# Performance work log

Hardware: AMD Instinct MI355X
Metric: run time of the kernel (lower is better)

## Reference

```python
"""Hybrid bidirectional encoder block (DEPTH layers, parallel head groups).

Per layer:
  mixing sub-layer: adaLN-modulated pre-RMSNorm -> ONE combined input projection whose
  columns are partitioned into [Fourier group | query heads | key heads | value heads].
  Fourier group: 8 channel groups of 64; real part of the 2-D DFT over (positions, group
  channels) followed by a per-group linear map (FNet style).
  Attention group: 8 query heads / 2 kv heads (GQA), QK RMS-norm, windowed (+-128 tokens)
  attention in banded 128-query blocks, T5 relative-position bias (table shared by all
  layers) and a learned per-head sink logit.
  Head-group outputs are concatenated -> ONE output projection -> adaLN gate -> residual.
  channel sub-layer: adaLN-modulated pre-RMSNorm -> expert-choice routed SwiGLU MoE
  (16 experts, each picks its top-C tokens of its own sequence, C = 2*SEQ/16) -> adaLN gate
  -> residual.

Inputs: x (BATCH, SEQ, D_MODEL), c (BATCH, D_MODEL), parameters stacked over DEPTH except
the shared relative-bias table (N_BUCKETS, N_Q_HEADS).
Output: (BATCH, SEQ, D_MODEL).
"""
import math
import jax, jax.numpy as jnp
from jax import lax

D_MODEL = 1024
BATCH = 32
SEQ = 2048
DEPTH = 1

HEAD_DIM = 64
MIX_WIDTH = D_MODEL
ATTN_WIDTH = MIX_WIDTH // 2
FOURIER_WIDTH = MIX_WIDTH - ATTN_WIDTH
N_FOURIER_GROUPS = FOURIER_WIDTH // HEAD_DIM
N_Q_HEADS = ATTN_WIDTH // HEAD_DIM
Q_PER_KV = 4
N_KV_HEADS = N_Q_HEADS // Q_PER_KV
KV_WIDTH = N_KV_HEADS * HEAD_DIM
IN_PROJ_WIDTH = FOURIER_WIDTH + ATTN_WIDTH + 2 * KV_WIDTH
WINDOW = 128
BLOCK = 128
N_BUCKETS = 32
MAX_DISTANCE = 128
N_EXPERTS = 16
CAPACITY_FACTOR = 2
D_EXPERT = 1024
N_ADA = 6
EPS = 1e-6


def rmsnorm(x, g):
    xf = x.astype(jnp.float32)
    y = xf * lax.rsqrt(jnp.mean(xf * xf, axis=-1, keepdims=True) + EPS)
    return (y * g.astype(jnp.float32)).astype(x.dtype)


def t5_bucket(rel):
    """Bidirectional T5 bucket of rel = key_pos - query_pos (int32)."""
    half = N_BUCKETS // 2
    max_exact = half // 2
    ret = jnp.where(rel > 0, half, 0)
    n = jnp.abs(rel)
    nf = jnp.maximum(n, 1).astype(jnp.float32)
    large = max_exact + (jnp.log(nf / max_exact) / math.log(MAX_DISTANCE / max_exact)
                         * (half - max_exact)).astype(jnp.int32)
    large = jnp.minimum(large, half - 1)
    return ret + jnp.where(n < max_exact, n, large)


def fourier_mix(u, w_f, b_f):
    B, S, _ = u.shape
    ug = u.reshape(B, S, N_FOURIER_GROUPS, HEAD_DIM).astype(jnp.float32)
    mixed = jnp.fft.fft2(ug, axes=(1, 3), norm="ortho").real.astype(u.dtype)
    y = jnp.einsum('bsgc,gcd->bsgd', mixed, w_f) + b_f
    return y.reshape(B, S, FOURIER_WIDTH)


def windowed_gqa(q, k, v, rel_bias, sink):
    B, S = q.shape[:2]
    nb = S // BLOCK
    span = BLOCK + 2 * WINDOW
    pad = ((0, 0), (WINDOW, WINDOW), (0, 0), (0, 0))
    kp = jnp.pad(k, pad)
    vp = jnp.pad(v, pad)
    rel = jnp.arange(span)[None, :] - WINDOW - jnp.arange(BLOCK)[:, None]
    bias = rel_bias[t5_bucket(rel)].astype(jnp.float32)
    bias = bias.transpose(2, 0, 1).reshape(N_KV_HEADS, Q_PER_KV, BLOCK, span)
    band = jnp.abs(rel) <= WINDOW
    sink_l = sink.astype(jnp.float32).reshape(N_KV_HEADS, Q_PER_KV, 1, 1)
    scale = HEAD_DIM ** -0.5

    def one_block(i):
        start = i * BLOCK
        qb = lax.dynamic_slice_in_dim(q, start, BLOCK, axis=1)
        kb = lax.dynamic_slice_in_dim(kp, start, span, axis=1)
        vb = lax.dynamic_slice_in_dim(vp, start, span, axis=1)
        kpos = start - WINDOW + jnp.arange(span)
        valid = band & ((kpos >= 0) & (kpos < S))[None, :]
        logits = jnp.einsum('bqkrd,bjkd->bkrqj', qb, kb).astype(jnp.float32) * scale + bias
        logits = jnp.where(valid, logits, -jnp.inf)
        m = jnp.maximum(jnp.max(logits, axis=-1, keepdims=True), sink_l)
        p = jnp.exp(logits - m)
        denom = jnp.sum(p, axis=-1, keepdims=True) + jnp.exp(sink_l - m)
        return jnp.einsum('bkrqj,bjkd->bqkrd', (p / denom).astype(vb.dtype), vb)

    outs = lax.map(one_block, jnp.arange(nb))
    return outs.transpose(1, 0, 2, 3, 4, 5).reshape(B, S, ATTN_WIDTH)


def expert_choice_moe(h, w_router, w_gate, w_up, w_down):
    B, S, D = h.shape
    cap = CAPACITY_FACTOR * S // N_EXPERTS
    aff = jax.nn.softmax(jnp.einsum('bsd,de->bse', h, w_router).astype(jnp.float32), axis=-1)
    g, idx = lax.top_k(aff.transpose(0, 2, 1), cap)
    xin = jax.vmap(lambda hb, ib: hb[ib])(h, idx)
    a = jnp.einsum('becd,edf->becf', xin, w_gate)
    u = jnp.einsum('becd,edf->becf', xin, w_up)
    y = jnp.einsum('becf,efd->becd', jax.nn.silu(a) * u, w_down)
    y = y * g[..., None].astype(y.dtype)
    return jax.vmap(lambda yb, ib: jnp.zeros((S, D), yb.dtype)
                    .at[ib.reshape(-1)].add(yb.reshape(-1, D)))(y, idx)


def setup_inputs(seed: int = 0) -> dict:
    key = jax.random.key(seed)
    ks = jax.random.split(key, 18)
    f32 = jnp.float32
    nrm = lambda k, shape, s: jax.random.normal(k, shape, f32) * s
    L, D = DEPTH, D_MODEL
    return {
        "x": nrm(ks[0], (BATCH, SEQ, D), 1.0),
        "c": nrm(ks[1], (BATCH, D), 1.0),
        "rel_bias": nrm(ks[2], (N_BUCKETS, N_Q_HEADS), 0.5),
        "w_ada": nrm(ks[3], (L, D, N_ADA * D), 0.5 * D ** -0.5),
        "b_ada": nrm(ks[4], (L, N_ADA * D), 0.02),
        "norm_mix_g": 1.0 + nrm(ks[5], (L, D), 0.02),
        "norm_ffn_g": 1.0 + nrm(ks[6], (L, D), 0.02),
        "w_in": nrm(ks[7], (L, D, IN_PROJ_WIDTH), D ** -0.5),
        "w_fourier": nrm(ks[8], (L, N_FOURIER_GROUPS, HEAD_DIM, HEAD_DIM), HEAD_DIM ** -0.5),
        "b_fourier": nrm(ks[9], (L, N_FOURIER_GROUPS, HEAD_DIM), 0.02),
        "q_norm_g": 1.0 + nrm(ks[10], (L, HEAD_DIM), 0.02),
        "k_norm_g": 1.0 + nrm(ks[11], (L, HEAD_DIM), 0.02),
        "sink": nrm(ks[12], (L, N_Q_HEADS), 1.0),
        "w_out": nrm(ks[13], (L, MIX_WIDTH, D), MIX_WIDTH ** -0.5),
        "w_router": nrm(ks[14], (L, D, N_EXPERTS), D ** -0.5),
        "w_gate": nrm(ks[15], (L, N_EXPERTS, D, D_EXPERT), D ** -0.5),
        "w_up": nrm(ks[16], (L, N_EXPERTS, D, D_EXPERT), D ** -0.5),
        "w_down": nrm(ks[17], (L, N_EXPERTS, D_EXPERT, D), D_EXPERT ** -0.5),
    }


def reference(x, c, rel_bias, w_ada, b_ada, norm_mix_g, norm_ffn_g, w_in, w_fourier,
              b_fourier, q_norm_g, k_norm_g, sink, w_out, w_router, w_gate, w_up, w_down):
    B, S, _ = x.shape
    split_cols = [FOURIER_WIDTH, FOURIER_WIDTH + ATTN_WIDTH, FOURIER_WIDTH + ATTN_WIDTH + KV_WIDTH]
    c_act = jax.nn.silu(c)
    for l in range(DEPTH):
        mod = jnp.einsum('bd,de->be', c_act, w_ada[l]) + b_ada[l]
        sh1, sc1, g1, sh2, sc2, g2 = [m[:, None, :] for m in jnp.split(mod, N_ADA, axis=-1)]

        h = rmsnorm(x, norm_mix_g[l]) * (1.0 + sc1) + sh1
        proj = jnp.einsum('bsd,de->bse', h, w_in[l])
        u_f, q, k, v = jnp.split(proj, split_cols, axis=-1)
        q = rmsnorm(q.reshape(B, S, N_KV_HEADS, Q_PER_KV, HEAD_DIM), q_norm_g[l])
        k = rmsnorm(k.reshape(B, S, N_KV_HEADS, HEAD_DIM), k_norm_g[l])
        v = v.reshape(B, S, N_KV_HEADS, HEAD_DIM)
        y_f = fourier_mix(u_f, w_fourier[l], b_fourier[l])
        y_a = windowed_gqa(q, k, v, rel_bias, sink[l])
        mixed = jnp.einsum('bse,ed->bsd', jnp.concatenate([y_f, y_a], axis=-1), w_out[l])
        x = x + g1 * mixed

        h2 = rmsnorm(x, norm_ffn_g[l]) * (1.0 + sc2) + sh2
        x = x + g2 * expert_choice_moe(h2, w_router[l], w_gate[l], w_up[l], w_down[l])
    return x
```

## Files before the change

kernel.hip:

```cpp
#include <hip/hip_runtime.h>
#include <cstdio>
#include <cstdint>

#define LAS __attribute__((address_space(3)))
#define GAS __attribute__((address_space(1)))
typedef unsigned short bf16;
typedef unsigned v4u __attribute__((ext_vector_type(4)));
typedef unsigned v2u __attribute__((ext_vector_type(2)));
typedef float f32x4 __attribute__((ext_vector_type(4)));
typedef short bf16x8 __attribute__((ext_vector_type(8)));

constexpr int NB = 32, SEQ = 2048, DM = 1024, MTOK = NB * SEQ;
constexpr int NPROJ = 1280, FW = 512, KOUT = 1024;
constexpr int NEXP = 16, CAP = 256, DEXP = 1024, NPAIR = NB * NEXP, NSLOT = NPAIR * CAP;
constexpr int NADA = 6 * DM;
constexpr float EPS = 1e-6f;
constexpr float LOG2E = 1.4426950408889634f;

constexpr size_t MiB = 1u << 20;
constexpr size_t WS_CTL = 0, CTL_BYTES = 1 * MiB;
constexpr size_t WS_MOD = 1 * MiB;
constexpr size_t WS_MAT = 1 * MiB + 896 * 1024;
constexpr size_t WS_MBT = 1 * MiB + 960 * 1024;
constexpr size_t WS_WIN = 2 * MiB;
constexpr size_t WS_WOUT = 5 * MiB;
constexpr size_t WS_T = 8 * MiB;
constexpr size_t WS_WGU = 16 * MiB;
constexpr size_t WS_WD = 80 * MiB;
constexpr size_t WS_AFF = 112 * MiB;
constexpr size_t WS_IDX = 116 * MiB;
constexpr size_t WS_GATE = 116 * MiB + 512 * 1024;
constexpr size_t WS_INV = 117 * MiB;
constexpr size_t WS_K = 122 * MiB;
constexpr size_t WS_V = 138 * MiB;
constexpr size_t WS_H = 160 * MiB;
constexpr size_t WS_ET = 288 * MiB;
constexpr size_t WS_OT = 320 * MiB;
constexpr size_t WS_U1024 = 1 * MiB + 832 * 1024;
constexpr size_t WS_Q = 352 * MiB;
constexpr size_t WS_YB = 160 * MiB;
constexpr size_t WS_Y = 416 * MiB;
constexpr size_t WS_PA = 544 * MiB;
constexpr size_t WS_H2 = 416 * MiB;
constexpr size_t WS_ACT = 608 * MiB;
constexpr size_t WS_DELTA = 864 * MiB;
constexpr size_t WS_END = 992 * MiB;

typedef __bf16 bf16x2_t __attribute__((ext_vector_type(2)));
__device__ __forceinline__ unsigned f2bf(float f) { return (unsigned)__builtin_bit_cast(unsigned short, (__bf16)f); }
__device__ __forceinline__ unsigned pk2(float lo, float hi) { bf16x2_t v; v.x = (__bf16)lo; v.y = (__bf16)hi; return __builtin_bit_cast(unsigned, v); }
__device__ __forceinline__ unsigned pk4_fp8(float a, float b, float c, float d) { int w = 0; w = __builtin_amdgcn_cvt_pk_fp8_f32(a, b, w, false); w = __builtin_amdgcn_cvt_pk_fp8_f32(c, d, w, true); return (unsigned)w; }
constexpr float W8S = 32.f, W8I = 1.f / 32.f;
__device__ __forceinline__ float bf2f(unsigned b) { return __builtin_bit_cast(float, b << 16); }
__device__ __forceinline__ float wave_sum(float v) {
#pragma unroll
    for (int o = 1; o < 64; o <<= 1) v += __shfl_xor(v, o);
    return v;
}
__device__ __forceinline__ float wave_max(float v) {
#pragma unroll
    for (int o = 1; o < 64; o <<= 1) v = fmaxf(v, __shfl_xor(v, o));
    return v;
}
__device__ __forceinline__ int lane_fresh() { int l; asm volatile("v_mbcnt_lo_u32_b32 %0, -1, 0\n\tv_mbcnt_hi_u32_b32 %0, -1, %0" : "=v"(l)); return l; }
__device__ __forceinline__ int t5_bucket(int rel) {
    const int ret = rel > 0 ? 16 : 0; const int n = rel < 0 ? -rel : rel;
    if (n < 8) return ret + n;
    int lg = 31 - __builtin_clz((unsigned)(n * n)) - 6;
    lg = lg > 7 ? 7 : lg;
    return ret + 8 + lg;
}

struct Args {
    const float* in[18]; float* out; unsigned char* ws; int ph_lo, ph_hi, li, pad;
};
typedef const __attribute__((address_space(4))) Args* KArgs;
__device__ __forceinline__ KArgs kargs() { KArgs p = (KArgs)__builtin_amdgcn_kernarg_segment_ptr(); asm volatile("" : "+s"(p)); return p; }
enum { I_X = 0, I_C, I_RELB, I_WADA, I_BADA, I_NMG, I_NFG, I_WIN, I_WF, I_BF, I_QG, I_KG, I_SINK, I_WOUT, I_WR, I_WG, I_WU, I_WD };

constexpr int NWAVES = 8, NTHR = 512;
constexpr int LDS_BYTES = 155648;

__device__ __forceinline__ void p0_fill_cs(const float* c, LAS float* cs, int tid) {
    for (int it = 0; it < 16; ++it) { const int k = it * 64 + (tid >> 3), b4 = tid & 7; f32x4 v;
#pragma unroll
        for (int j = 0; j < 4; ++j) { const float x = c[(4 * b4 + j) * DM + k]; v[j] = x / (1.f + expf(-x)); }
        *(LAS f32x4*)(cs + k * 32 + 4 * b4) = v; }
}
__device__ __forceinline__ void p0_mod(KArgs a, LAS unsigned char* lds, int tid, int G) {
    LAS float* cs = (LAS float*)lds;
    const float* c = a->in[I_C];
    p0_fill_cs(c, cs, tid);
    __syncthreads();
    float* MOD = (float*)(a->ws + WS_MOD);
    const float* w_ada = a->in[I_WADA]; const float* b_ada = a->in[I_BADA];
    const int wave = tid >> 6, lane = tid & 63, kk = lane >> 5, j = lane & 31;
    for (int it = blockIdx.x; it < 256; it += G) {
        const int col0 = it * 24;
        float acc[32];
#pragma unroll
        for (int b = 0; b < 32; ++b) acc[b] = 0.f;
        if (j < 24) {
#pragma unroll 1
            for (int hf = 0; hf < 4; ++hf) {
                float w[16];
#pragma unroll
                for (int i = 0; i < 16; ++i) w[i] = w_ada[(size_t)(wave * 128 + 2 * (hf * 16 + i) + kk) * NADA + col0 + j];
#pragma unroll
                for (int i = 0; i < 16; ++i) { const int k = wave * 128 + 2 * (hf * 16 + i) + kk;
#pragma unroll
                    for (int b4 = 0; b4 < 8; ++b4) { const f32x4 cv = *(const LAS f32x4*)(cs + k * 32 + 4 * b4); acc[4 * b4] += cv.x * w[i]; acc[4 * b4 + 1] += cv.y * w[i]; acc[4 * b4 + 2] += cv.z * w[i]; acc[4 * b4 + 3] += cv.w * w[i]; }
                    asm volatile("" ::: "memory"); }
            }
        }
        __syncthreads();
        LAS float* part = (LAS float*)lds;
        if (j < 24) {
#pragma unroll
            for (int b = 0; b < 32; ++b) part[((wave * 2 + kk) * 32 + b) * 24 + j] = acc[b]; }
        __syncthreads();
        for (int o = tid; o < 768; o += NTHR) { const int bb = o / 24, jj = o % 24; float s = b_ada[col0 + jj];
            for (int p = 0; p < 16; ++p) s += part[(p * 32 + bb) * 24 + jj];
            MOD[bb * NADA + col0 + jj] = s; }
        __syncthreads();
        if (it + G < 256) { p0_fill_cs(c, cs, tid); __syncthreads(); }
    }
}
__device__ __forceinline__ void p0_transpose_item(const float* W, int N, bf16* WT, int ldk, int koff, int drow0, int hi_off, LAS float* scr, int k0, int n0, int lane) {
    f32x4 v[16];
#pragma unroll
    for (int i = 0; i < 16; ++i) v[i] = __builtin_nontemporal_load((const f32x4*)(W + (size_t)(k0 + 4 * i + (lane >> 4)) * N + n0 + 4 * (lane & 15)));
#pragma unroll
    for (int i = 0; i < 16; ++i) { const int kk = 4 * i + (lane >> 4); *(LAS f32x4*)(scr + kk * 64 + 4 * ((lane & 15) ^ (kk >> 3))) = v[i]; }
    asm volatile("s_waitcnt lgkmcnt(0)" ::: "memory");
    const int c = lane & 7;
#pragma unroll
    for (int j = 0; j < 8; ++j) { const int n = (lane >> 3) + 8 * j; float e[8];
#pragma unroll
        for (int t = 0; t < 8; ++t) e[t] = scr[(8 * c + t) * 64 + 4 * ((n >> 2) ^ c) + (n & 3)];
        v4u o; o.x = pk2(e[0], e[1]); o.y = pk2(e[2], e[3]); o.z = pk2(e[4], e[5]); o.w = pk2(e[6], e[7]);
        *(v4u*)(WT + (size_t)(drow0 + (n & 31) + hi_off * (n >> 5)) * ldk + koff + k0 + 8 * c) = o; }
    asm volatile("s_waitcnt lgkmcnt(0)" ::: "memory");
}
__device__ __forceinline__ void p0_transpose_item_fp8(const float* W, int N, unsigned char* WT, int drow0, LAS float* scr, int k0, int n0, int lane) {
    f32x4 v[16];
#pragma unroll
    for (int i = 0; i < 16; ++i) v[i] = __builtin_nontemporal_load((const f32x4*)(W + (size_t)(k0 + 4 * i + (lane >> 4)) * N + n0 + 4 * (lane & 15)));
#pragma unroll
    for (int i = 0; i < 16; ++i) { const int kk = 4 * i + (lane >> 4); *(LAS f32x4*)(scr + kk * 64 + 4 * ((lane & 15) ^ (kk >> 3))) = v[i]; }
    asm volatile("s_waitcnt lgkmcnt(0)" ::: "memory");
    const int n = lane;
#pragma unroll
    for (int c = 0; c < 8; c += 2) { float e[16];
#pragma unroll
        for (int t = 0; t < 16; ++t) { const int k = 8 * c + t; e[t] = scr[k * 64 + 4 * ((n >> 2) ^ (k >> 3)) + (n & 3)] * W8S; }
        v4u o; o.x = pk4_fp8(e[0], e[1], e[2], e[3]); o.y = pk4_fp8(e[4], e[5], e[6], e[7]); o.z = pk4_fp8(e[8], e[9], e[10], e[11]); o.w = pk4_fp8(e[12], e[13], e[14], e[15]);
        *(v4u*)(WT + (size_t)(drow0 + n) * 1024 + k0 + 8 * c) = o; }
    asm volatile("s_waitcnt lgkmcnt(0)" ::: "memory");
}
__device__ __forceinline__ void p0_maps(KArgs a, LAS unsigned char* lds, int tid, int G) {
    LAS float* wf = (LAS float*)lds;
    LAS float* ct = wf + 4096;
    LAS float* st = ct + 64;
    bf16* MAT = (bf16*)(a->ws + WS_MAT); bf16* MBT = (bf16*)(a->ws + WS_MBT);
    const float* w_f = a->in[I_WF];
    const float scale = 0.0027621358640099515f;
    for (int g = blockIdx.x; g < 8; g += G) {
        for (int i = tid; i < 4096; i += NTHR) wf[i] = w_f[g * 4096 + i];
        if (tid < 64) { ct[tid] = cospif((float)tid / 32.f); st[tid] = sinpif((float)tid / 32.f); }
        __syncthreads();
        for (int o = tid; o < 4096; o += NTHR) { const int d = o >> 6, c = o & 63; float sc = 0.f, ss = 0.f;
            for (int m = 0; m < 64; ++m) { const float w = wf[m * 64 + d]; const int ph = (m * c) & 63; sc += ct[ph] * w; ss += st[ph] * w; }
            MAT[g * 4096 + o] = (bf16)f2bf(sc * scale); MBT[g * 4096 + o] = (bf16)f2bf(-ss * scale); }
        __syncthreads();
    }
}
__device__ __forceinline__ void p0_rest(KArgs a, LAS unsigned char* lds, int tid, int wave, int lane, int vcu, int G) {
    LAS float* scr = (LAS float*)(lds + wave * 16384);
    const int gw = vcu * NWAVES + wave, NGW = G * NWAVES;
    bf16* WIN_T = (bf16*)(a->ws + WS_WIN); bf16* WOUT_T = (bf16*)(a->ws + WS_WOUT); unsigned char* WGU = a->ws + WS_WGU; unsigned char* WD = a->ws + WS_WD;
    constexpr int I_A = 16 * 20, I_B = 16 * 16, I_E = 16 * 16;
    constexpr int NITEMS = I_A + I_B + 16 * 3 * I_E;
    for (int it = gw; it < NITEMS; it += NGW) {
        int r = it;
        if (r < I_A) { const int kb = r / 20, nb = r % 20, n0 = nb * 64;
            const int t = n0 >> 8, hh = (n0 & 255) >> 6, drow = 256 * t + 32 * hh, hi = 128;
            p0_transpose_item(a->in[I_WIN], NPROJ, WIN_T, DM, 0, drow, hi, scr, kb * 64, n0, lane); continue; }
        r -= I_A;
        if (r < I_B) { const int kb = r / 16, nb = r % 16; p0_transpose_item(a->in[I_WOUT], DM, WOUT_T, KOUT, 0, nb * 64, 32, scr, kb * 64, nb * 64, lane); continue; }
        r -= I_B;
        const int e = r / (3 * I_E), r2 = r % (3 * I_E), which = r2 / I_E, r3 = r2 % I_E, kb = r3 / 16, nb = r3 % 16, n0 = nb * 64;
        if (which == 0) p0_transpose_item_fp8(a->in[I_WG] + (size_t)e * DM * DEXP, DEXP, WGU + (size_t)e * 2048 * 1024, 256 * (n0 >> 7) + (n0 & 127), scr, kb * 64, n0, lane);
        else if (which == 1) p0_transpose_item_fp8(a->in[I_WU] + (size_t)e * DM * DEXP, DEXP, WGU + (size_t)e * 2048 * 1024, 256 * (n0 >> 7) + 128 + (n0 & 127), scr, kb * 64, n0, lane);
        else p0_transpose_item_fp8(a->in[I_WD] + (size_t)e * DEXP * DM, DM, WD + (size_t)e * 1024 * 1024, n0, scr, kb * 64, n0, lane);
    }
    bf16* T = (bf16*)(a->ws + WS_T);
    for (int r = gw; r < 2048; r += NGW) {
#pragma unroll
        for (int i2 = 0; i2 < 2; ++i2) { const int s0 = i2 * 512 + lane * 8; float v[8];
#pragma unroll
            for (int j = 0; j < 8; ++j) { const int sp = s0 + j;
                v[j] = (r < 1024) ? cospif((float)((r * sp) & 2047) / 1024.f) : sinpif((float)(((r - 1024) * sp) & 2047) / 1024.f); }
            v4u o; o.x = pk2(v[0], v[1]); o.y = pk2(v[2], v[3]); o.z = pk2(v[4], v[5]); o.w = pk2(v[6], v[7]);
            *(v4u*)(T + (size_t)r * 1024 + s0) = o; }
    }
}

__device__ __forceinline__ void ld_row_f32(const float* p, int lane, f32x4 (&v)[4]) {
    v[0] = __builtin_nontemporal_load((const f32x4*)(p + 8 * lane)); v[1] = __builtin_nontemporal_load((const f32x4*)(p + 8 * lane + 4)); v[2] = __builtin_nontemporal_load((const f32x4*)(p + 512 + 8 * lane)); v[3] = __builtin_nontemporal_load((const f32x4*)(p + 512 + 8 * lane + 4)); }
__device__ __forceinline__ void ld_row_f32c(const float* p, int lane, f32x4 (&v)[4]) {
    v[0] = *(const f32x4*)(p + 8 * lane); v[1] = *(const f32x4*)(p + 8 * lane + 4); v[2] = *(const f32x4*)(p + 512 + 8 * lane); v[3] = *(const f32x4*)(p + 512 + 8 * lane + 4); }
__device__ __forceinline__ void ld_row_bf(const bf16* p, int lane, v4u (&d)[2]) { d[0] = __builtin_nontemporal_load((const v4u*)(p + 8 * lane)); d[1] = __builtin_nontemporal_load((const v4u*)(p + 512 + 8 * lane)); }
__device__ __forceinline__ void add_bf(f32x4 (&v)[4], const v4u (&d)[2]) {
#pragma unroll
    for (int h = 0; h < 2; ++h) { v[2 * h].x += bf2f(d[h].x & 0xffffu); v[2 * h].y += bf2f(d[h].x >> 16); v[2 * h].z += bf2f(d[h].y & 0xffffu); v[2 * h].w += bf2f(d[h].y >> 16);
        v[2 * h + 1].x += bf2f(d[h].z & 0xffffu); v[2 * h + 1].y += bf2f(d[h].z >> 16); v[2 * h + 1].z += bf2f(d[h].w & 0xffffu); v[2 * h + 1].w += bf2f(d[h].w >> 16); } }
__device__ __forceinline__ void st_row_bf(bf16* p, int lane, const f32x4 (&v)[4]) {
#pragma unroll
    for (int h = 0; h < 2; ++h) { v4u w; w.x = pk2(v[2 * h].x, v[2 * h].y); w.y = pk2(v[2 * h].z, v[2 * h].w); w.z = pk2(v[2 * h + 1].x, v[2 * h + 1].y); w.w = pk2(v[2 * h + 1].z, v[2 * h + 1].w); __builtin_nontemporal_store(w, (v4u*)(p + 512 * h + 8 * lane)); } }
__device__ __forceinline__ void st_row_bf_plain(bf16* p, int lane, const f32x4 (&v)[4]) {
#pragma unroll
    for (int h = 0; h < 2; ++h) { v4u w; w.x = pk2(v[2 * h].x, v[2 * h].y); w.y = pk2(v[2 * h].z, v[2 * h].w); w.z = pk2(v[2 * h + 1].x, v[2 * h + 1].y); w.w = pk2(v[2 * h + 1].z, v[2 * h + 1].w); *(v4u*)(p + 512 * h + 8 * lane) = w; } }
__device__ __forceinline__ void ld_row_fp8(const unsigned char* p, int lane, v2u (&d)[2]) { d[0] = __builtin_nontemporal_load((const v2u*)(p + 8 * lane)); d[1] = __builtin_nontemporal_load((const v2u*)(p + 512 + 8 * lane)); }
__device__ __forceinline__ void add_fp8(f32x4 (&v)[4], const v2u (&d)[2]) {
    typedef float f2 __attribute__((ext_vector_type(2)));
#pragma unroll
    for (int h = 0; h < 2; ++h) { const f2 a = __builtin_amdgcn_cvt_pk_f32_fp8((int)d[h].x, false), b = __builtin_amdgcn_cvt_pk_f32_fp8((int)d[h].x, true), c = __builtin_amdgcn_cvt_pk_f32_fp8((int)d[h].y, false), e = __builtin_amdgcn_cvt_pk_f32_fp8((int)d[h].y, true);
        v[2 * h].x += a.x; v[2 * h].y += a.y; v[2 * h].z += b.x; v[2 * h].w += b.y; v[2 * h + 1].x += c.x; v[2 * h + 1].y += c.y; v[2 * h + 1].z += e.x; v[2 * h + 1].w += e.y; } }
__device__ __forceinline__ void st_row_fp8(unsigned char* p, int lane, const f32x4 (&v)[4]) {
#pragma unroll
    for (int h = 0; h < 2; ++h) { v2u w; w.x = pk4_fp8(v[2 * h].x, v[2 * h].y, v[2 * h].z, v[2 * h].w); w.y = pk4_fp8(v[2 * h + 1].x, v[2 * h + 1].y, v[2 * h + 1].z, v[2 * h + 1].w); *(v2u*)(p + 512 * h + 8 * lane) = w; } }
__device__ __forceinline__ float ssq4(const f32x4 (&v)[4]) { float s = 0.f;
#pragma unroll
    for (int j = 0; j < 4; ++j) s += (v[j].x * v[j].x + v[j].y * v[j].y) + (v[j].z * v[j].z + v[j].w * v[j].w);
    return s; }

__device__ __forceinline__ size_t h_row(int tok) { const int b = tok >> 11, s_ = tok & 2047; int t, r;
    if (s_ < 1024) { t = s_ >> 7; r = s_ & 127; } else if (s_ == 1024) { t = 0; r = 128; } else { const int sp = SEQ - s_; t = sp >> 7; r = 128 + (sp & 127); }
    return (size_t)(b * 8 + t) * 256 + r; }
__device__ __forceinline__ void p1_pair(const f32x4 (&va)[4], const f32x4 (&vb)[4], const f32x4 (&gs)[4], const f32x4 (&sh)[4], bf16* ha, bf16* hb, int lane) {
    float s0 = ssq4(va), s1 = ssq4(vb);
#pragma unroll
    for (int o = 1; o < 64; o <<= 1) { s0 += __shfl_xor(s0, o); s1 += __shfl_xor(s1, o); }
    const float r0 = 1.f / sqrtf(s0 * (1.f / DM) + EPS), r1 = 1.f / sqrtf(s1 * (1.f / DM) + EPS);
    f32x4 o[4];
#pragma unroll
    for (int j = 0; j < 4; ++j) o[j] = va[j] * r0 * gs[j] + sh[j];
    st_row_bf_plain(ha, lane, o);
#pragma unroll
    for (int j = 0; j < 4; ++j) o[j] = vb[j] * r1 * gs[j] + sh[j];
    st_row_bf_plain(hb, lane, o);
}
__device__ __forceinline__ void p1_h(KArgs a, int wave, int lane, int vcu, int G) {
    const int gw = vcu * NWAVES + wave, NGW = G * NWAVES;
    const float* MOD = (const float*)(a->ws + WS_MOD); const float* g = a->in[I_NMG]; const float* x = a->in[I_X]; bf16* H = (bf16*)(a->ws + WS_H);
    f32x4 gg[4]; ld_row_f32c(g, lane, gg);
    const int nst = MTOK / 4 / NGW;
    f32x4 a0[4], a1[4], b0[4], b1[4];
    { const float* xr = x + (size_t)(4 * gw) * DM; ld_row_f32(xr, lane, a0); ld_row_f32(xr + DM, lane, a1); }
    for (int it = 0; it < nst; ++it) {
        const int row0 = 4 * (it * NGW + gw), b = row0 / SEQ;
        const float* xr = x + (size_t)row0 * DM;
        ld_row_f32(xr + 2 * DM, lane, b0); ld_row_f32(xr + 3 * DM, lane, b1);
        f32x4 gs[4], sh[4];
        { f32x4 sc[4]; ld_row_f32c(MOD + b * NADA + DM, lane, sc); ld_row_f32c(MOD + b * NADA, lane, sh);
#pragma unroll
          for (int j = 0; j < 4; ++j) gs[j] = gg[j] * (sc[j] + 1.f); }
        p1_pair(a0, a1, gs, sh, H + h_row(row0) * DM, H + h_row(row0 + 1) * DM, lane);
        if (it + 1 < nst) { const float* xn = x + (size_t)(4 * ((it + 1) * NGW + gw)) * DM; ld_row_f32(xn, lane, a0); ld_row_f32(xn + DM, lane, a1); }
        p1_pair(b0, b1, gs, sh, H + h_row(row0 + 2) * DM, H + h_row(row0 + 3) * DM, lane);
    }
}

__device__ __forceinline__ float bfly16(const float (&t)[16], int lane) {
    const bool b5 = lane & 32, b4 = lane & 16, b3 = lane & 8, b2 = lane & 4;
    float u8[8], u4[4], u2[2], u1;
#pragma unroll
    for (int i = 0; i < 8; ++i) { const float send = b5 ? t[i] : t[i + 8], keep = b5 ? t[i + 8] : t[i]; u8[i] = keep + __shfl_xor(send, 32); }
#pragma unroll
    for (int i = 0; i < 4; ++i) { const float send = b4 ? u8[i] : u8[i + 4], keep = b4 ? u8[i + 4] : u8[i]; u4[i] = keep + __shfl_xor(send, 16); }
#pragma unroll
    for (int i = 0; i < 2; ++i) { const float send = b3 ? u4[i] : u4[i + 2], keep = b3 ? u4[i + 2] : u4[i]; u2[i] = keep + __shfl_xor(send, 8); }
    { const float send = b2 ? u2[0] : u2[1], keep = b2 ? u2[1] : u2[0]; u1 = keep + __shfl_xor(send, 4); }
    u1 += __shfl_xor(u1, 2); u1 += __shfl_xor(u1, 1);
    return u1;
}
__device__ __forceinline__ void dot16(const f32x4 (&v)[4], const LAS float* wr, int lane, float (&t)[16]) {
#pragma unroll
    for (int e = 0; e < 16; ++e) { float t0 = 0.f;
#pragma unroll
        for (int j = 0; j < 4; ++j) { const f32x4 w4 = *(const LAS f32x4*)(wr + e * 1024 + 256 * j + 4 * lane); t0 += (v[j].x * w4.x + v[j].y * w4.y) + (v[j].z * w4.z + v[j].w * w4.w); }
        t[e] = t0; asm volatile("" ::: "memory"); }
}
__device__ __forceinline__ void dot16x2(const f32x4 (&v0)[4], const f32x4 (&v1)[4], const LAS float* wr, int lane, float (&t0)[16], float (&t1)[16]) {
#pragma unroll
    for (int e = 0; e < 16; ++e) { f32x4 a0 = {0.f, 0.f, 0.f, 0.f}, a1 = a0;
#pragma unroll
        for (int j = 0; j < 4; ++j) { const f32x4 w4 = *(const LAS f32x4*)(wr + e * 1024 + 256 * j + 4 * lane); a0 += v0[j] * w4; a1 += v1[j] * w4; }
        t0[e] = (a0.x + a0.y) + (a0.z + a0.w); t1[e] = (a1.x + a1.y) + (a1.z + a1.w); asm volatile("" ::: "memory"); }
}
__device__ __forceinline__ void p5_router(KArgs a, LAS unsigned char* lds, int tid, int wave, int lane, int vcu, int G) {
    LAS float* wr = (LAS float*)lds;
    const float* w_router = a->in[I_WR];
    for (int i = tid; i < DM * NEXP; i += NTHR) { const int k = i >> 4, e = i & 15;
        wr[e * 1024 + 256 * (2 * (k >> 9) + ((k >> 2) & 1)) + 4 * ((k >> 3) & 63) + (k & 3)] = w_router[i]; }
    __syncthreads();
    const int gw = vcu * NWAVES + wave, NGW = G * NWAVES;
    const float* MOD = (const float*)(a->ws + WS_MOD); const float* g = a->in[I_NFG]; const float* x = a->in[I_X]; const bf16* DELTA = (const bf16*)(a->ws + WS_DELTA);
    unsigned char* H2 = a->ws + WS_H2; float* AFF = (float*)(a->ws + WS_AFF);
    for (int blk = gw; blk < MTOK / 32; blk += NGW) {
        const int row0 = blk * 32, b = row0 / SEQ;
        f32x4 gs[4], sh[4]; float ce;
        { f32x4 gg[4], sc[4]; ld_row_f32c(g, lane, gg); ld_row_f32c(MOD + b * NADA + 4 * DM, lane, sc); ld_row_f32c(MOD + b * NADA + 3 * DM, lane, sh);
#pragma unroll
          for (int j = 0; j < 4; ++j) gs[j] = gg[j] * (sc[j] + 1.f);
          float t[16]; dot16(sh, wr, lane, t); ce = bfly16(t, lane); }
        const float* xr = x + (size_t)row0 * DM; const bf16* dr = DELTA + (size_t)row0 * DM;
        f32x4 vn0[4], vn1[4]; v4u dn0[2], dn1[2];
        ld_row_f32(xr, lane, vn0); ld_row_bf(dr, lane, dn0); ld_row_f32(xr + DM, lane, vn1); ld_row_bf(dr + DM, lane, dn1);
        for (int r = 0; r < 32; r += 2) {
            f32x4 v0[4], v1[4];
#pragma unroll
            for (int j = 0; j < 4; ++j) { v0[j] = vn0[j]; v1[j] = vn1[j]; }
            add_bf(v0, dn0); add_bf(v1, dn1);
            if (r + 2 < 32) { ld_row_f32(xr + (size_t)(r + 2) * DM, lane, vn0); ld_row_bf(dr + (size_t)(r + 2) * DM, lane, dn0); ld_row_f32(xr + (size_t)(r + 3) * DM, lane, vn1); ld_row_bf(dr + (size_t)(r + 3) * DM, lane, dn1); }
            float s0 = ssq4(v0), s1 = ssq4(v1);
#pragma unroll
            for (int j = 0; j < 4; ++j) { v0[j] = v0[j] * gs[j]; v1[j] = v1[j] * gs[j]; }
            float t0[16], t1[16]; dot16x2(v0, v1, wr, lane, t0, t1);
            float lg0 = bfly16(t0, lane), lg1 = bfly16(t1, lane);
#pragma unroll
            for (int o = 1; o < 64; o <<= 1) { s0 += __shfl_xor(s0, o); s1 += __shfl_xor(s1, o); }
            const float rs0 = 1.f / sqrtf(s0 * (1.f / DM) + EPS), rs1 = 1.f / sqrtf(s1 * (1.f / DM) + EPS);
#pragma unroll
            for (int j = 0; j < 4; ++j) { v0[j] = v0[j] * rs0 + sh[j]; v1[j] = v1[j] * rs1 + sh[j]; }
            st_row_fp8(H2 + (size_t)(row0 + r) * DM, lane, v0); st_row_fp8(H2 + (size_t)(row0 + r + 1) * DM, lane, v1);
            lg0 = lg0 * rs0 + ce; lg1 = lg1 * rs1 + ce;
            float mx0 = lg0, mx1 = lg1;
#pragma unroll
            for (int o = 4; o < 64; o <<= 1) { mx0 = fmaxf(mx0, __shfl_xor(mx0, o)); mx1 = fmaxf(mx1, __shfl_xor(mx1, o)); }
            const float p0 = expf(lg0 - mx0), p1 = expf(lg1 - mx1); float sum0 = p0, sum1 = p1;
#pragma unroll
            for (int o = 4; o < 64; o <<= 1) { sum0 += __shfl_xor(sum0, o); sum1 += __shfl_xor(sum1, o); }
            if ((lane & 3) == 0) { float* ap = AFF + ((size_t)b * NEXP + ((lane >> 2) & 15)) * SEQ + (row0 + r - b * SEQ); ap[0] = p0 / sum0; ap[1] = p1 / sum1; }
        }
    }
    __syncthreads();
}

__device__ __forceinline__ void p6_topk(KArgs a, LAS unsigned char* lds, int tid, int G) {
    LAS unsigned* hist = (LAS unsigned*)lds;
    LAS unsigned* sel = hist + 256;
    LAS unsigned* wtot = hist + 264;
    const float* AFF = (const float*)(a->ws + WS_AFF); int* IDX = (int*)(a->ws + WS_IDX); float* GATE = (float*)(a->ws + WS_GATE); int* INV = (int*)(a->ws + WS_INV);
    const int lane = tid & 63, wave = tid >> 6;
    for (int it = blockIdx.x; it < NPAIR; it += G) {
        const int b = it >> 4, e = it & 15;
        const v4u kv = *(const v4u*)(AFF + (size_t)it * SEQ + 4 * tid);
        const unsigned key[4] = {kv.x, kv.y, kv.z, kv.w};
        unsigned prefix = 0u, mask = 0u, krem = CAP;
#pragma unroll 1
        for (int shift = 24; shift >= 0; shift -= 8) {
            if (tid < 256) hist[tid] = 0u;
            __syncthreads();
#pragma unroll
            for (int i = 0; i < 4; ++i) if ((key[i] & mask) == prefix) __hip_atomic_fetch_add(hist + ((key[i] >> shift) & 255u), 1u, __ATOMIC_RELAXED, __HIP_MEMORY_SCOPE_WORKGROUP);
            __syncthreads();
            if (wave == 0) {
                const unsigned h0 = hist[4 * lane], h1 = hist[4 * lane + 1], h2 = hist[4 * lane + 2], h3 = hist[4 * lane + 3];
                const unsigned tot = h0 + h1 + h2 + h3; unsigned inc = tot;
#pragma unroll
                for (int o = 1; o < 64; o <<= 1) { const unsigned t = __shfl_down(inc, o); if (lane + o < 64) inc += t; }
                const unsigned above3 = inc - tot, above2 = above3 + h3, above1 = above2 + h2, above0 = above1 + h1;
                if (above3 < krem && krem <= above3 + h3) { sel[0] = 4 * lane + 3; sel[1] = krem - above3; }
                if (above2 < krem && krem <= above2 + h2) { sel[0] = 4 * lane + 2; sel[1] = krem - above2; }
                if (above1 < krem && krem <= above1 + h1) { sel[0] = 4 * lane + 1; sel[1] = krem - above1; }
                if (above0 < krem && krem <= above0 + h0) { sel[0] = 4 * lane;     sel[1] = krem - above0; }
            }
            __syncthreads();
            prefix |= sel[0] << shift; mask |= 255u << shift; krem = sel[1];
        }
        unsigned cg = 0, ce = 0;
#pragma unroll
        for (int i = 0; i < 4; ++i) { cg += key[i] > prefix; ce += key[i] == prefix; }
        unsigned pk = cg | (ce << 16), inc = pk;
#pragma unroll
        for (int o = 1; o < 64; o <<= 1) { const unsigned t = __shfl_up(inc, o); if (lane >= o) inc += t; }
        if (lane == 63) wtot[wave] = inc;
        __syncthreads();
        unsigned base = 0;
        for (int w = 0; w < wave; ++w) base += wtot[w];
        unsigned excl = base + inc - pk; unsigned ng = excl & 0xffffu, ne = excl >> 16;
#pragma unroll
        for (int i = 0; i < 4; ++i) { const int s_ = 4 * tid + i; int slot = -1;
            if (key[i] > prefix) { slot = (int)(ng + (ne < krem ? ne : krem)); ++ng; }
            else if (key[i] == prefix) { if (ne < krem) slot = (int)(ng + ne); ++ne; }
            if (slot >= 0) { IDX[it * CAP + slot] = s_; GATE[it * CAP + slot] = __builtin_bit_cast(float, key[i]); }
            INV[((size_t)b * SEQ + s_) * NEXP + e] = slot; }
        __syncthreads();
    }
}

__device__ __forceinline__ void p9_rows2(const f32x4 (&xa)[4], const v4u (&da)[2], const f32x4 (&xb)[4], const v4u (&db)[2], int inv, int q0, const unsigned char* YBb, const f32x4 (&g2)[4], float* oa, float* ob, int lane) {
    f32x4 acc0[4], acc1[4];
#pragma unroll
    for (int j = 0; j < 4; ++j) { acc0[j] = (f32x4){0.f, 0.f, 0.f, 0.f}; acc1[j] = (f32x4){0.f, 0.f, 0.f, 0.f}; }
    const unsigned long long bal = __ballot(inv >= 0);
    unsigned m0 = (unsigned)(bal >> (16 * q0)) & 0xffffu, m1 = (unsigned)(bal >> (16 * q0 + 16)) & 0xffffu;
    while (m0 | m1) {
        int ea0 = -1, ea1 = -1, eb0 = -1, eb1 = -1;
        if (m0) { ea0 = __builtin_ctz(m0); m0 &= m0 - 1; } if (m0) { ea1 = __builtin_ctz(m0); m0 &= m0 - 1; }
        if (m1) { eb0 = __builtin_ctz(m1); m1 &= m1 - 1; } if (m1) { eb1 = __builtin_ctz(m1); m1 &= m1 - 1; }
        v2u ya0[2], ya1[2], yb0[2], yb1[2];
        if (ea0 >= 0) { const int c = __builtin_amdgcn_readlane(inv, q0 * 16 + ea0); ld_row_fp8(YBb + ((size_t)ea0 * CAP + c) * DM, lane, ya0); }
        if (ea1 >= 0) { const int c = __builtin_amdgcn_readlane(inv, q0 * 16 + ea1); ld_row_fp8(YBb + ((size_t)ea1 * CAP + c) * DM, lane, ya1); }
        if (eb0 >= 0) { const int c = __builtin_amdgcn_readlane(inv, q0 * 16 + 16 + eb0); ld_row_fp8(YBb + ((size_t)eb0 * CAP + c) * DM, lane, yb0); }
        if (eb1 >= 0) { const int c = __builtin_amdgcn_readlane(inv, q0 * 16 + 16 + eb1); ld_row_fp8(YBb + ((size_t)eb1 * CAP + c) * DM, lane, yb1); }
        if (ea0 >= 0) add_fp8(acc0, ya0); if (ea1 >= 0) add_fp8(acc0, ya1);
        if (eb0 >= 0) add_fp8(acc1, yb0); if (eb1 >= 0) add_fp8(acc1, yb1);
    }
    f32x4 o[4];
#pragma unroll
    for (int j = 0; j < 4; ++j) o[j] = xa[j];
    add_bf(o, da);
#pragma unroll
    for (int j = 0; j < 4; ++j) { o[j] = o[j] + g2[j] * acc0[j]; __builtin_nontemporal_store(o[j], (f32x4*)(oa + 512 * (j >> 1) + 8 * lane + 4 * (j & 1))); }
#pragma unroll
    for (int j = 0; j < 4; ++j) o[j] = xb[j];
    add_bf(o, db);
#pragma unroll
    for (int j = 0; j < 4; ++j) { o[j] = o[j] + g2[j] * acc1[j]; __builtin_nontemporal_store(o[j], (f32x4*)(ob + 512 * (j >> 1) + 8 * lane + 4 * (j & 1))); }
}
__device__ __forceinline__ void p9_combine(KArgs a, int wave, int lane, int vcu, int G) {
    const int gw = vcu * NWAVES + wave, NGW = G * NWAVES;
    const float* MOD = (const float*)(a->ws + WS_MOD); const unsigned char* YB = a->ws + WS_YB;   const int* INV = (const int*)(a->ws + WS_INV); float* out = a->out;
    const float* x = a->in[I_X]; const bf16* DELTA = (const bf16*)(a->ws + WS_DELTA);
    for (int blk = gw; blk < MTOK / 32; blk += NGW) {
        const int row0 = blk * 32, b = row0 / SEQ;
        f32x4 g2[4]; ld_row_f32c(MOD + b * NADA + 5 * DM, lane, g2);
#pragma unroll
        for (int j = 0; j < 4; ++j) g2[j] = g2[j] * W8I;
        const unsigned char* YBb = YB + (size_t)b * NEXP * CAP * DM;
        const float* xr = x + (size_t)row0 * DM; const bf16* dr = DELTA + (size_t)row0 * DM; float* orow = out + (size_t)row0 * DM;
        f32x4 xa0[4], xa1[4], xb0[4], xb1[4]; v4u da0[2], da1[2], db0[2], db1[2];
        ld_row_f32(xr, lane, xa0); ld_row_bf(dr, lane, da0); ld_row_f32(xr + DM, lane, xa1); ld_row_bf(dr + DM, lane, da1);
        int inv = INV[(size_t)row0 * NEXP + lane];
        for (int r = 0; r < 32; r += 4) {
            ld_row_f32(xr + (size_t)(r + 2) * DM, lane, xb0); ld_row_bf(dr + (size_t)(r + 2) * DM, lane, db0); ld_row_f32(xr + (size_t)(r + 3) * DM, lane, xb1); ld_row_bf(dr + (size_t)(r + 3) * DM, lane, db1);
            const int invn = (r + 4 < 32) ? INV[(size_t)(row0 + r + 4) * NEXP + lane] : 0;
            p9_rows2(xa0, da0, xa1, da1, inv, 0, YBb, g2, orow + (size_t)r * DM, orow + (size_t)(r + 1) * DM, lane);
            if (r + 4 < 32) { ld_row_f32(xr + (size_t)(r + 4) * DM, lane, xa0); ld_row_bf(dr + (size_t)(r + 4) * DM, lane, da0); ld_row_f32(xr + (size_t)(r + 5) * DM, lane, xa1); ld_row_bf(dr + (size_t)(r + 5) * DM, lane, da1); }
            p9_rows2(xb0, db0, xb1, db1, inv, 2, YBb, g2, orow + (size_t)(r + 2) * DM, orow + (size_t)(r + 3) * DM, lane);
            inv = invn;
        }
    }
}

#define XB_TMO      128
#define XB_XCNT(j)  (256  + 64 * (j))
#define XB_XSUB(j)  (1280 + 64 * (j))
#define XB_XGEN(j)  (2304 + 64 * (j))
#define XB_TOP      3328
#define XB_TOPGEN   3392
#define XCD_BAR_WORDS 3456
#define XB_SPIN_CAP (1u << 22)
__device__ __forceinline__ unsigned xb_ld(unsigned* p)              { return __hip_atomic_load(p, __ATOMIC_RELAXED, __HIP_MEMORY_SCOPE_AGENT); }
__device__ __forceinline__ unsigned xb_add(unsigned* p, unsigned v) { return __hip_atomic_fetch_add(p, v, __ATOMIC_RELAXED, __HIP_MEMORY_SCOPE_AGENT); }
__device__ __forceinline__ unsigned xb_xcc_id() { return (unsigned)__builtin_amdgcn_s_getreg((3 << 11) | 20) & 0xFu; }
#define XB_SPIN(cond, bar) do { unsigned _sp = 0; while (cond) { __builtin_amdgcn_s_sleep(1); \
    if ((++_sp & 255u) == 0u) { if (xb_ld(&(bar)[XB_TMO])) break; if (_sp > XB_SPIN_CAP) { atomicAdd(&(bar)[XB_TMO], 1u); break; } } } } while (0)
struct XcdBarrier { unsigned* bar; unsigned x; volatile LAS unsigned* st; };
__device__ __forceinline__ XcdBarrier xcd_barrier_post(unsigned* bar, volatile LAS unsigned* st, int wave) {
    XcdBarrier b; b.bar = bar; b.x = xb_xcc_id(); b.st = st;
    if (wave == 0 && lane_fresh() == 0) (void)xb_add(&bar[XB_XCNT(b.x)], 1u);
    return b;
}
__device__ __forceinline__ void xcd_barrier_complete(unsigned* bar, unsigned x, unsigned& nloc, unsigned& nx) {
    const unsigned G = gridDim.x * gridDim.y * gridDim.z;
    unsigned sum, cnt, mine, sp = 0u;
    for (;;) {
        sum = 0u; cnt = 0u; mine = 0u;
#pragma unroll
        for (unsigned j = 0; j < 16; ++j) { const unsigned c = xb_ld(&bar[XB_XCNT(j)]); sum += c; cnt += (c > 0u) ? 1u : 0u; mine = (j == x) ? c : mine; }
        if (sum == G) break;
        __builtin_amdgcn_s_sleep(1);
        if ((++sp & 255u) == 0u) { if (xb_ld(&bar[XB_TMO])) break; if (sp > XB_SPIN_CAP) { atomicAdd(&bar[XB_TMO], 1u); break; } }
    }
    nloc = mine > 0u ? mine : 1u; nx = cnt > 0u ? cnt : 1u;
}
__device__ __forceinline__ void xcd_barrier(const XcdBarrier& b, int wave) {
    asm volatile("s_waitcnt vmcnt(0)" ::: "memory");
    __syncthreads();
    if (wave == 0 && lane_fresh() == 0) {
        unsigned* bar = b.bar;
        __builtin_amdgcn_s_waitcnt(0);
        unsigned nloc = b.st[0], nx = b.st[1];
        if (nloc == 0u) { xcd_barrier_complete(bar, b.x, nloc, nx); b.st[0] = nloc; b.st[1] = nx; }
        const unsigned old = xb_add(&bar[XB_XSUB(b.x)], 1u);
        const unsigned gen = old / nloc;
        if (old + 1u == (gen + 1u) * nloc) {
            __builtin_amdgcn_fence(__ATOMIC_RELEASE, "agent");
            asm volatile("s_waitcnt vmcnt(0)" ::: "memory");
            const unsigned og = xb_add(&bar[XB_TOP], 1u);
            const unsigned tg = og / nx;
            if (og + 1u == (tg + 1u) * nx) xb_add(&bar[XB_TOPGEN], 1u);
            else XB_SPIN(xb_ld(&bar[XB_TOPGEN]) == tg, bar);
            __builtin_amdgcn_fence(__ATOMIC_ACQUIRE, "agent");
            xb_add(&bar[XB_XGEN(b.x)], 1u);
            asm volatile("s_waitcnt vmcnt(0)" ::: "memory");
        } else {
            XB_SPIN(xb_ld(&bar[XB_XGEN(b.x)]) == gen, bar);
            __builtin_amdgcn_fence(__ATOMIC_ACQUIRE, "agent");
            asm volatile("s_waitcnt vmcnt(0)" ::: "memory");
        }
    }
    __syncthreads();
}

#ifndef PG8_ALIGN_EPI
#define PG8_ALIGN_EPI 1
#endif
namespace pg8 {
constexpr int BM = 256, BK = 64, HALF = 128, HTB = HALF * BK * 2, STAGE_BYTES = 8 * HTB, NXCD = 8, WGM = 8;
constexpr int UTAB_OFF = 147456 + 1024, MAXU = 24;
__host__ __device__ __forceinline__ int lds_byte(int r, int c) { const int st = (r >> 4) * 2 + (c >> 5), rr = r & 15, cc = c & 31, ob = rr * 64 + cc * 2; return st * 1024 + (ob ^ (((ob >> 9) & 1) << 5)); }
__host__ __device__ __forceinline__ void stage_rc(int b, int& R, int& C) { const int st = b / 1024, sb = b % 1024, swz = sb ^ (((sb >> 9) & 1) << 5); R = (st >> 1) * 16 + swz / 64; C = (st & 1) * 32 + (swz % 64) / 2; }
__host__ __device__ __forceinline__ int perm32(int rho) { const int n = rho >> 4, i = rho & 15; return 8 * (i >> 2) + 4 * n + (i & 3); }
typedef int v8i __attribute__((ext_vector_type(8))); typedef int v4i __attribute__((ext_vector_type(4)));
__device__ __forceinline__ v8i cat8(bf16x8 lo, bf16x8 hi) { return __builtin_shufflevector(__builtin_bit_cast(v4i, lo), __builtin_bit_cast(v4i, hi), 0, 1, 2, 3, 4, 5, 6, 7); }
struct Unit { int pm, pn; };
struct StaticOrder {
    int nM, nN, nwg, G, c;
    __device__ void init(int M, int N, int G_, int c_) { nM = M / BM; nN = N / BM; nwg = nM * nN; G = G_; c = c_; }
    __device__ bool next(int i, Unit& u) const {
        const long L = (long)i * G + c; if (L >= nwg) return false;
        int wgid = (int)L; { const int q = nwg / NXCD, r = nwg % NXCD, xcd = wgid % NXCD, off = wgid / NXCD; wgid = (xcd < r ? xcd * (q + 1) : r * (q + 1) + (xcd - r) * q) + off; }
        const int nig = WGM * nN, gid = wgid / nig, fm = gid * WGM, gsz = (nM - fm) < WGM ? (nM - fm) : WGM;
        u.pm = fm + ((wgid % nig) % gsz); u.pn = (wgid % nig) / gsz; return true;
    }
};
template <class Epi, class Prob>
__device__ __forceinline__ void gemm_phase(LAS unsigned char* lds, const Prob& P, const Epi& E, const int wid) {
    const int lane = lane_fresh(), tid = wid * 64 + lane, wr = wid >> 2, wc = wid & 3, fr = lane & 15, fq = lane >> 4;
    constexpr bool F8 = Prob::FP8;
    constexpr int KB = F8 ? 1024 : 2048, nt = KB / 128;
    constexpr bool GA = Prob::GATHER; constexpr bool B16 = Prob::B16; constexpr bool AIL = Prob::AIL;
    constexpr size_t rstepB = (size_t)(B16 ? 128 : 64) * KB, hstepB = (size_t)(B16 ? 8 : HALF) * KB;
    unsigned voB, voA; int gR0; unsigned gC2; const size_t rstep64 = (size_t)64 * KB;
    { int R0, C0; stage_rc(tid * 16, R0, C0); voA = (unsigned)(R0 * KB + C0 * 2);
      if constexpr (AIL) { const int cb = C0 * 2; voA = (unsigned)((R0 >> 5) * 32768 + (R0 & 15) * 2048 + ((R0 >> 4) & 1) * 32 + (cb >> 5) * 64 + (cb & 31)); } gR0 = R0; gC2 = (unsigned)C0 * 2u;
      const int Rb0 = B16 ? 64 * (R0 >> 5) + 16 * ((R0 & 15) >> 2) + 4 * ((R0 >> 4) & 1) + (R0 & 3) : (R0 & ~31) + perm32(R0 & 31); voB = (unsigned)(Rb0 * KB + C0 * 2); }
    const size_t kstep = (size_t)(BK * 2), hstep = (size_t)HALF * KB, kstepA = AIL ? 256 : kstep;
    const unsigned ldsw = (unsigned)wid * 1024u;
    const int aoff = lds_byte(wr * 64 + fr, fq * 8), boff = lds_byte(wc * 32 + fr, fq * 8);
#define PG8_SA(b, h) (((b) * 2 + (h)) * HTB)
#define PG8_SB(b, h) ((4 + (b) * 2 + (h)) * HTB)
#define PG8_STAGE2(bufoff, gbase, vo0, vo1) do { \
        __builtin_amdgcn_global_load_lds((const unsigned*)((const char*)(gbase) + (vo0)), (LAS unsigned*)(lds + (bufoff) + ldsw), 16, 0, 0); \
        __builtin_amdgcn_global_load_lds((const unsigned*)((const char*)(gbase) + (vo1)), (LAS unsigned*)(lds + (bufoff) + ldsw + 8192), 16, 0, 0); } while (0)
#define PG8_STAGE(bufoff, gbase, vo) do { \
        __builtin_amdgcn_global_load_lds((const unsigned*)((const char*)(gbase) + (vo)), (LAS unsigned*)(lds + (bufoff) + ldsw), 16, 0, 0); \
        __builtin_amdgcn_global_load_lds((const unsigned*)((const char*)(gbase) + rstep64 + (vo)), (LAS unsigned*)(lds + (bufoff) + ldsw + 8192), 16, 0, 0); } while (0)
#define PG8_STAGEB(bufoff, gbase) do { \
        __builtin_amdgcn_global_load_lds((const unsigned*)((const char*)(gbase) + (voB)), (LAS unsigned*)(lds + (bufoff) + ldsw), 16, 0, 0); \
        __builtin_amdgcn_global_load_lds((const unsigned*)((const char*)(gbase) + rstepB + (voB)), (LAS unsigned*)(lds + (bufoff) + ldsw + 8192), 16, 0, 0); } while (0)
#define PG8_GOFF(UIX, h) do { if constexpr (GA) { const LAS unsigned* _gp = P.goff + (UIX) * 256 + (h) * 128 + gR0; go0 = _gp[0]; go1 = _gp[64]; } } while (0)
#define PG8_STAGE_A(bufoff, gbase, UIX, h) do { if constexpr (GA) { const unsigned _v0 = go0 + gC2, _v1 = go1 + gC2; PG8_STAGE2(bufoff, gbase, _v0, _v1); } \
        else { PG8_STAGE(bufoff, (gbase) + (size_t)(h) * hstep, voA); } } while (0)
#define PG8_LDA(dst, b, h) do { _Pragma("unroll") for (int m = 0; m < 4; ++m) { const bf16x8 lo_ = *(const LAS bf16x8*)(lds + PG8_SA(b, h) + aoff + m * 2048), hi_ = *(const LAS bf16x8*)(lds + PG8_SA(b, h) + aoff + m * 2048 + 1024); \
        if constexpr (F8) dst##8[m] = cat8(lo_, hi_); else { dst[m][0] = lo_; dst[m][1] = hi_; } } } while (0)
#define PG8_LDB(dst, b, h) do { _Pragma("unroll") for (int n = 0; n < 2; ++n) { const bf16x8 lo_ = *(const LAS bf16x8*)(lds + PG8_SB(b, h) + boff + n * 2048), hi_ = *(const LAS bf16x8*)(lds + PG8_SB(b, h) + boff + n * 2048 + 1024); \
        if constexpr (F8) dst##8[n] = cat8(lo_, hi_); else { dst[n][0] = lo_; dst[n][1] = hi_; } } } while (0)
#define PG8_MMA(ai, bj, At, Bt) do { __builtin_amdgcn_s_setprio(1); _Pragma("unroll") for (int m = 0; m < 4; ++m) _Pragma("unroll") for (int n = 0; n < 2; ++n) { \
        if constexpr (F8) asm volatile("v_mfma_f32_16x16x128_f8f6f4 %0, %1, %2, %0" : "+v"(acc[ai][bj][m][n]) : "v"(Bt##8[n]), "v"(At##8[m])); \
        else { _Pragma("unroll") for (int k = 0; k < 2; ++k) acc[ai][bj][m][n] = __builtin_amdgcn_mfma_f32_16x16x32_bf16(Bt[n][k], At[m][k], acc[ai][bj][m][n], 0, 0, 0); } } \
        __builtin_amdgcn_s_setprio(0); } while (0)
#define PG8_WAIT_V(n) asm volatile("s_waitcnt vmcnt(" #n ")" ::: "memory")
#define PG8_WAIT_L(n) asm volatile("s_waitcnt lgkmcnt(" #n ")" ::: "memory")
#define PG8_BAR __builtin_amdgcn_s_barrier()
#define PG8_SCHED __builtin_amdgcn_sched_barrier(0)
#define PG8_BODY(VA1, VAX) do { \
            PG8_GOFF(VA1, 1); PG8_LDB(B0, 0, 0); PG8_LDB(B1, 0, 1); PG8_SCHED; PG8_LDA(At, 0, 0); PG8_STAGE_A(PG8_SA(1, 1), a1, VA1, 1); \
            PG8_WAIT_V(8); PG8_WAIT_L(0); PG8_BAR; PG8_MMA(0, 0, At, B0); PG8_MMA(0, 1, At, B1); PG8_BAR; PG8_SCHED; \
            PG8_GOFF(VAX, 0); PG8_LDA(At, 0, 1); PG8_STAGEB(PG8_SB(0, 0), b2); PG8_STAGEB(PG8_SB(0, 1), b2 + hstepB); PG8_STAGE_A(PG8_SA(0, 0), a2, VAX, 0); \
            PG8_WAIT_V(8); PG8_WAIT_L(0); PG8_BAR; PG8_MMA(1, 0, At, B0); PG8_MMA(1, 1, At, B1); PG8_BAR; PG8_SCHED; \
            PG8_GOFF(VAX, 1); PG8_LDB(B0, 1, 0); PG8_LDB(B1, 1, 1); PG8_SCHED; PG8_LDA(At, 1, 0); PG8_STAGE_A(PG8_SA(0, 1), a2, VAX, 1); \
            PG8_WAIT_V(8); PG8_WAIT_L(0); PG8_BAR; PG8_MMA(0, 0, At, B0); PG8_MMA(0, 1, At, B1); PG8_BAR; PG8_SCHED; \
            PG8_GOFF(VAX, 0); PG8_LDA(At, 1, 1); PG8_STAGEB(PG8_SB(1, 0), b3); PG8_STAGEB(PG8_SB(1, 1), b3 + hstepB); PG8_STAGE_A(PG8_SA(1, 0), a3, VAX, 0); \
            PG8_WAIT_V(8); PG8_WAIT_L(0); PG8_BAR; PG8_MMA(1, 0, At, B0); PG8_MMA(1, 1, At, B1); PG8_BAR; PG8_SCHED; } while (0)
    LAS int* utab = (LAS int*)(lds + UTAB_OFF);
    if (tid <= MAXU) { Unit t; const bool ok = (tid < MAXU) && P.next(tid, t); utab[tid] = ok ? (t.pm | (t.pn << 16)) : -1; }
    __syncthreads();
    Unit cur, nxt; nxt.pm = 0; nxt.pn = 0; int ui = 0;
    { const int e = __builtin_amdgcn_readfirstlane(utab[0]); if (e < 0) return; cur.pm = e & 0xffff; cur.pn = e >> 16; }
    f32x4 acc[2][2][4][2];
#pragma unroll
    for (int a = 0; a < 2; ++a)
#pragma unroll
        for (int b = 0; b < 2; ++b)
#pragma unroll
            for (int m = 0; m < 4; ++m)
#pragma unroll
                for (int n = 0; n < 2; ++n) acc[a][b][m][n] = (f32x4){0.f, 0.f, 0.f, 0.f};
    bf16x8 At[4][2], B0[2][2], B1[2][2]; v8i At8[4], B08[2], B18[2];
    const char* cA = P.a_base(cur); const char* cB = P.b_base(cur);
    unsigned go0 = 0u, go1 = 0u;
    PG8_STAGEB(PG8_SB(0, 0), cB); PG8_STAGEB(PG8_SB(0, 1), cB + hstepB); PG8_GOFF(0, 0); PG8_STAGE_A(PG8_SA(0, 0), cA, 0, 0); PG8_GOFF(0, 1); PG8_STAGE_A(PG8_SA(0, 1), cA, 0, 1);
    if (wr == 1) PG8_BAR;
    PG8_WAIT_V(2); PG8_BAR;
    PG8_STAGEB(PG8_SB(1, 0), cB + kstep); PG8_GOFF(0, 0); PG8_STAGE_A(PG8_SA(1, 0), cA + kstepA, 0, 0); PG8_STAGEB(PG8_SB(1, 1), cB + hstepB + kstep);
    PG8_WAIT_V(6); PG8_BAR;
    for (;;) {
        const int en = __builtin_amdgcn_readfirstlane(utab[ui + 1]); const bool has_next = en >= 0; nxt.pm = en & 0xffff; nxt.pn = (en >> 16) & 0xffff;
        const char* nA = has_next ? P.a_base(nxt) : cA; const char* nB = has_next ? P.b_base(nxt) : cB;
        int ntr = nt - 2; asm volatile("" : "+s"(ntr));
#pragma nounroll
        for (int t = 0; t < ntr; t += 2) {
            const char* a1 = cA + (size_t)(t + 1) * kstepA;
            const char* a2 = cA + (size_t)(t + 2) * kstepA; const char* b2 = cB + (size_t)(t + 2) * kstep;
            const char* a3 = a2 + kstepA; const char* b3 = b2 + kstep;
            PG8_BODY(ui, ui);
        }
        {
            const char* a1 = cA + (size_t)(nt - 1) * kstepA;
            const char* a2 = nA; const char* b2 = nB; const char* a3 = a2 + kstepA; const char* b3 = b2 + kstep;
            const int uin = has_next ? ui + 1 : ui;
            PG8_BODY(ui, uin);
        }
        if constexpr (F8) asm volatile("s_nop 15\n\ts_nop 15" ::: "memory");
        if (PG8_ALIGN_EPI) { if (wr == 0) PG8_BAR; }
        { const int le = lane_fresh(); E(acc, cur, wr, wc, le & 15, le >> 4, ui); }
        if (!has_next) break;
#pragma unroll
        for (int a = 0; a < 2; ++a)
#pragma unroll
            for (int b = 0; b < 2; ++b)
#pragma unroll
                for (int m = 0; m < 4; ++m)
#pragma unroll
                    for (int n = 0; n < 2; ++n) acc[a][b][m][n] = (f32x4){0.f, 0.f, 0.f, 0.f};
        cur = nxt; cA = nA; cB = nB; ++ui;
        if (PG8_ALIGN_EPI) { if (wr == 1) PG8_BAR; }
    }
    PG8_WAIT_V(0);
    if (!PG8_ALIGN_EPI) { if (wr == 0) PG8_BAR; }
    PG8_BAR;
#undef PG8_BODY
#undef PG8_SA
#undef PG8_SB
#undef PG8_STAGE
#undef PG8_STAGE2
#undef PG8_STAGEB
#undef PG8_STAGE_A
#undef PG8_GOFF
#undef PG8_LDA
#undef PG8_LDB
#undef PG8_MMA
#undef PG8_WAIT_V
#undef PG8_WAIT_L
#undef PG8_BAR
#undef PG8_SCHED
}
}

struct PbPlain : pg8::StaticOrder {
    const bf16* A; const bf16* Bt; int K;
    __device__ __forceinline__ const char* a_base(const pg8::Unit& u) const { return (const char*)(A + (size_t)u.pm * 256 * K); }
    __device__ __forceinline__ const char* b_base(const pg8::Unit& u) const { return (const char*)(Bt + (size_t)u.pn * 256 * K); }
    static constexpr bool GATHER = false, FP8 = false, B16 = false, AIL = false; LAS const unsigned* goff;
};
constexpr int GOFF_OFF = 131072;
__device__ __forceinline__ int pair_token(int t, int r) { if (r < 128) return 128 * t + r; const int sp = 128 * t + r - 128; return sp == 0 ? 1024 : SEQ - sp; }
struct PbDft {
    const bf16* T; const bf16* ET; const bf16* OT; int K, G, c; LAS const unsigned* goff;
    static constexpr bool GATHER = false, FP8 = false, B16 = false, AIL = false;
    __device__ __forceinline__ bool next(int i, pg8::Unit& u) const { const int L = (i >> 1) * G + c; if (L >= 256) return false; u.pm = (L >> 6) + 4 * (i & 1); u.pn = L & 63; return true; }
    __device__ __forceinline__ const char* a_base(const pg8::Unit& u) const { return (const char*)(T + (size_t)u.pm * 256 * K); }
    __device__ __forceinline__ const char* b_base(const pg8::Unit& u) const { return (const char*)((u.pm < 4 ? ET : OT) + (size_t)u.pn * 256 * K); }
};

struct PbMoe1 {
    const unsigned char* H2; const unsigned char* WGU; LAS const unsigned* goff; int K, G, c;
    __device__ __forceinline__ bool next(int i, pg8::Unit& u) const { const int L = i * G + c; if (L >= NPAIR * 8) return false;
        const int e = L >> 8, w = L & 255, x = w & 7, j = w >> 3, b = (j >> 3) * 8 + x; u.pm = b * 16 + e; u.pn = j & 7; return true; }
    __device__ __forceinline__ const char* a_base(const pg8::Unit&) const { return (const char*)H2; }
    __device__ __forceinline__ const char* b_base(const pg8::Unit& u) const { return (const char*)(WGU + ((size_t)(u.pm & 15) * 2048 + u.pn * 256) * 1024); }
    static constexpr bool GATHER = true, FP8 = true, B16 = false, AIL = false;
};
struct PbMoe2 {
    const unsigned char* ACT; const unsigned char* WD; int K, G, c;
    __device__ __forceinline__ bool next(int i, pg8::Unit& u) const { const int L = i * G + c; if (L >= NPAIR * 4) return false;
        const int e = L >> 7, w = L & 127, x = w & 7, j = w >> 3, b = (j >> 2) * 8 + x; u.pm = b * 16 + e; u.pn = j & 3; return true; }
    __device__ __forceinline__ const char* a_base(const pg8::Unit& u) const { return (const char*)(ACT + (size_t)u.pm * 256 * 1024); }
    __device__ __forceinline__ const char* b_base(const pg8::Unit& u) const { return (const char*)(WD + ((size_t)(u.pm & 15) * 1024 + u.pn * 256) * 1024); }
    static constexpr bool GATHER = false, FP8 = true, B16 = true, AIL = true; LAS const unsigned* goff;
};
typedef f32x4 AccT[2][2][4][2];
__device__ __forceinline__ v4u pack8(const f32x4& a, const f32x4& b) { v4u w; w.x = pk2(a.x, a.y); w.y = pk2(a.z, a.w); w.z = pk2(b.x, b.y); w.w = pk2(b.z, b.w); return w; }
struct EpiInProj { LAS unsigned char* lds;
    __device__ __forceinline__ void operator()(const AccT& acc, const pg8::Unit& u, int wr, int wc, int fr, int fq, int) const {
        KArgs ka = kargs(); unsigned char* ws = ka->ws;
        bf16* ET = (bf16*)(ws + WS_ET); bf16* OT = (bf16*)(ws + WS_OT); float* U1024 = (float*)(ws + WS_U1024); const bf16* MAT = (const bf16*)(ws + WS_MAT); const bf16* MBT = (const bf16*)(ws + WS_MBT);
        bf16* Q = (bf16*)(ws + WS_Q); bf16* Kb = (bf16*)(ws + WS_K); bf16* V = (bf16*)(ws + WS_V); const float* qg = ka->in[I_QG]; const float* kg = ka->in[I_KG];
        const int b = u.pm >> 3, t = u.pm & 7;
        if (u.pn < 2) {
            const int gg = 4 * u.pn + wc;
            const bf16* ma = MAT + gg * 4096 + fr * 64 + 8 * fq; const bf16* mb = MBT + gg * 4096 + fr * 64 + 8 * fq;
            bf16x8 fa[4][2], fb[4][2];
#pragma unroll
            for (int db = 0; db < 4; ++db) { fa[db][0] = *(const bf16x8*)(ma + db * 1024); fa[db][1] = *(const bf16x8*)(ma + db * 1024 + 32); fb[db][0] = *(const bf16x8*)(mb + db * 1024); fb[db][1] = *(const bf16x8*)(mb + db * 1024 + 32); }
            LAS unsigned short* tile = (LAS unsigned short*)(lds + GOFF_OFF + 8192 + (wr * 4 + wc) * 1024);
            const int l64 = fr + 16 * fq, dd = l64 >> 2, chn = l64 & 3;
#pragma unroll
            for (int mp = 0; mp < 2; ++mp) {
                bf16x8 ef[2][2], of[2][2], uf[2];
#pragma unroll
                for (int mm = 0; mm < 2; ++mm) { const int m = 2 * mp + mm; const bool tok0 = (t == 0 && wr == 0 && m == 0 && fr == 0);
#pragma unroll
                    for (int bj = 0; bj < 2; ++bj) { f32x4 e0 = acc[0][bj][m][0] + acc[1][bj][m][0], e1 = acc[0][bj][m][1] + acc[1][bj][m][1], o0 = acc[0][bj][m][0] - acc[1][bj][m][0], o1 = acc[0][bj][m][1] - acc[1][bj][m][1];
                        if (tok0) { e0 = acc[0][bj][m][0]; e1 = acc[0][bj][m][1]; o0 = (f32x4){0.f, 0.f, 0.f, 0.f}; o1 = o0; }
                        ef[mm][bj] = __builtin_bit_cast(bf16x8, pack8(e0, e1)); of[mm][bj] = __builtin_bit_cast(bf16x8, pack8(o0, o1));
                        if (m == 0) uf[bj] = __builtin_bit_cast(bf16x8, pack8(acc[1][bj][0][0], acc[1][bj][0][1])); } }
#pragma unroll
                for (int db = 0; db < 4; ++db) {
                    f32x4 em[2], om[2];
#pragma unroll
                    for (int mm = 0; mm < 2; ++mm) { em[mm] = (f32x4){0.f, 0.f, 0.f, 0.f}; om[mm] = em[mm];
                        em[mm] = __builtin_amdgcn_mfma_f32_16x16x32_bf16(fa[db][0], ef[mm][0], em[mm], 0, 0, 0); em[mm] = __builtin_amdgcn_mfma_f32_16x16x32_bf16(fa[db][1], ef[mm][1], em[mm], 0, 0, 0);
                        om[mm] = __builtin_amdgcn_mfma_f32_16x16x32_bf16(fb[db][0], of[mm][0], om[mm], 0, 0, 0); om[mm] = __builtin_amdgcn_mfma_f32_16x16x32_bf16(fb[db][1], of[mm][1], om[mm], 0, 0, 0); }
                    const unsigned o = (unsigned)(((unsigned)b * 512u + gg * 64 + 16 * db + dd) * 1024u + 128 * t + wr * 64 + 32 * mp + 8 * chn);
                    LAS unsigned short* tw = tile + (4 * fq) * 32 + fr;
                    tw[0] = (unsigned short)f2bf(em[0].x); tw[32] = (unsigned short)f2bf(em[0].y); tw[64] = (unsigned short)f2bf(em[0].z); tw[96] = (unsigned short)f2bf(em[0].w);
                    tw[16] = (unsigned short)f2bf(em[1].x); tw[48] = (unsigned short)f2bf(em[1].y); tw[80] = (unsigned short)f2bf(em[1].z); tw[112] = (unsigned short)f2bf(em[1].w);
                    asm volatile("" ::: "memory");
                    { const v4u ve = *(const LAS v4u*)(tile + dd * 32 + 8 * chn); asm volatile("" ::: "memory"); *(v4u*)(ET + o) = ve; }
                    tw[0] = (unsigned short)f2bf(om[0].x); tw[32] = (unsigned short)f2bf(om[0].y); tw[64] = (unsigned short)f2bf(om[0].z); tw[96] = (unsigned short)f2bf(om[0].w);
                    tw[16] = (unsigned short)f2bf(om[1].x); tw[48] = (unsigned short)f2bf(om[1].y); tw[80] = (unsigned short)f2bf(om[1].z); tw[112] = (unsigned short)f2bf(om[1].w);
                    asm volatile("" ::: "memory");
                    { const v4u vo = *(const LAS v4u*)(tile + dd * 32 + 8 * chn); asm volatile("" ::: "memory"); *(v4u*)(OT + o) = vo; }
                    if (mp == 0 && t == 0 && wr == 0) {
                        f32x4 um = {0.f, 0.f, 0.f, 0.f};
                        um = __builtin_amdgcn_mfma_f32_16x16x32_bf16(fa[db][0], uf[0], um, 0, 0, 0); um = __builtin_amdgcn_mfma_f32_16x16x32_bf16(fa[db][1], uf[1], um, 0, 0, 0);
                        if (fr == 0) *(f32x4*)(U1024 + b * 512 + gg * 64 + 16 * db + 4 * fq) = um; }
                } }
        } else {
            const int hg = (u.pn - 2) * 4 + wc;
            const bool isq = hg < 8, isk = (hg >= 8 && hg < 10);
            const float* gain = isq ? qg : kg;
            f32x4 gv[2][2];
#pragma unroll
            for (int bj = 0; bj < 2; ++bj)
#pragma unroll
                for (int n = 0; n < 2; ++n) gv[bj][n] = *(const f32x4*)(gain + 32 * bj + 8 * fq + 4 * n);
            bf16* base; int ld, hoff;
            if (isq) { base = Q; ld = 512; hoff = hg * 64; } else if (isk) { base = Kb; ld = 128; hoff = (hg - 8) * 64; } else { base = V; ld = 128; hoff = (hg - 10) * 64; }
#pragma unroll
            for (int ai = 0; ai < 2; ++ai)
#pragma unroll
                for (int m = 0; m < 4; ++m) { float ss = 0.f;
#pragma unroll
                    for (int bj = 0; bj < 2; ++bj)
#pragma unroll
                        for (int n = 0; n < 2; ++n) { const f32x4 v = acc[ai][bj][m][n]; ss += (v.x * v.x + v.y * v.y) + (v.z * v.z + v.w * v.w); }
                    ss += __shfl_xor(ss, 16); ss += __shfl_xor(ss, 32);
                    const float rs = (isq || isk) ? 1.f / sqrtf(ss * (1.f / 64.f) + EPS) : 1.f;
                    const int tok = b * SEQ + pair_token(t, ai * 128 + wr * 64 + m * 16 + fr);
                    bf16* rowp = base + (unsigned)((unsigned)tok * ld + hoff + 8 * fq);
#pragma unroll
                    for (int bj = 0; bj < 2; ++bj) { f32x4 v0 = acc[ai][bj][m][0] * rs, v1 = acc[ai][bj][m][1] * rs; if (isq || isk) { v0 = v0 * gv[bj][0]; v1 = v1 * gv[bj][1]; } *(v4u*)(rowp + 32 * bj) = pack8(v0, v1); } }
        }
    }
};
struct EpiDft {
    __device__ __forceinline__ void operator()(const AccT& acc, const pg8::Unit& u, int wr, int wc, int fr, int fq, int) const {
        KArgs ka = kargs(); unsigned char* ws = ka->ws; bf16* Y = (bf16*)(ws + WS_Y); float* PA = (float*)(ws + WS_PA); const float* U1024 = (const float*)(ws + WS_U1024); const float* bfv = ka->in[I_BF];
        const int b = u.pn >> 1; const bool cosr = u.pm < 4; const float sgn = (fr & 1) ? -1.f : 1.f;
        float* pa = PA + (size_t)((u.pm & 3) * 64 + u.pn) * 65536;
        bf16* yb = Y + (unsigned)((unsigned)b * SEQ * KOUT);
#pragma unroll
        for (int bj = 0; bj < 2; ++bj) { const int cl = bj * 128 + wc * 32 + 8 * fq, ch = (u.pn & 1) * 256 + cl;
            f32x4 ua, ub;
            if (cosr) { ua = *(const f32x4*)(U1024 + b * 512 + ch) * sgn; ub = *(const f32x4*)(U1024 + b * 512 + ch + 4) * sgn; }
            else { ua = *(const f32x4*)(bfv + ch); ub = *(const f32x4*)(bfv + ch + 4); }
#pragma unroll
            for (int ai = 0; ai < 2; ++ai)
#pragma unroll
                for (int m = 0; m < 4; ++m) { const int rl = ai * 128 + wr * 64 + m * 16 + fr, k = (u.pm & 3) * 256 + rl;
                    float* pp = pa + rl * 256 + cl;
                    if (cosr) { *(f32x4*)pp = acc[ai][bj][m][0] + ua; *(f32x4*)(pp + 4) = acc[ai][bj][m][1] + ub; }
                    else { const f32x4 p0 = *(const f32x4*)pp + ua, p1 = *(const f32x4*)(pp + 4) + ub;
                        *(v4u*)(yb + (unsigned)(k * KOUT + ch)) = pack8(p0 + acc[ai][bj][m][0], p1 + acc[ai][bj][m][1]);
                        if (k > 0) *(v4u*)(yb + (unsigned)((SEQ - k) * KOUT + ch)) = pack8(p0 - acc[ai][bj][m][0], p1 - acc[ai][bj][m][1]); } } }
    }
};
struct EpiOut {
    __device__ __forceinline__ void operator()(const AccT& acc, const pg8::Unit& u, int wr, int wc, int fr, int fq, int) const {
        KArgs ka = kargs(); unsigned char* ws = ka->ws; bf16* DELTA = (bf16*)(ws + WS_DELTA);
        const int row0 = u.pm * 256 + wr * 64 + fr, b = row0 / SEQ, col0 = u.pn * 256 + wc * 32 + 8 * fq;
        const float* g1p = (const float*)(ws + WS_MOD) + b * NADA + 2 * DM + col0;
#pragma unroll
        for (int bj = 0; bj < 2; ++bj) { const f32x4 ga = *(const f32x4*)(g1p + bj * 128), gb = *(const f32x4*)(g1p + bj * 128 + 4);
#pragma unroll
            for (int ai = 0; ai < 2; ++ai)
#pragma unroll
                for (int m = 0; m < 4; ++m) { const unsigned off = (unsigned)(row0 + ai * 128 + m * 16) * DM + col0;
                    __builtin_nontemporal_store(pack8(ga * acc[ai][bj][m][0], gb * acc[ai][bj][m][1]), (v4u*)(DELTA + off + bj * 128)); } }
    }
};
__device__ __forceinline__ float silu_mul(float g, float u) { return g * u * __builtin_amdgcn_rcpf(1.f + __builtin_amdgcn_exp2f(-LOG2E * g)); }
struct EpiSwiGLU { static constexpr bool SPLIT = false;
    __device__ __forceinline__ void operator()(const AccT& acc, const pg8::Unit& u, int wr, int wc, int fr, int fq, int) const {
        unsigned char* ACT = kargs()->ws + WS_ACT;
#pragma unroll
        for (int ai = 0; ai < 2; ++ai)
#pragma unroll
            for (int mp = 0; mp < 2; ++mp) { v2u w[2];
#pragma unroll
                for (int mm = 0; mm < 2; ++mm) { const int m = 2 * mp + mm; f32x4 o[2];
#pragma unroll
                    for (int n = 0; n < 2; ++n) { const f32x4 g = acc[ai][0][m][n] * W8I, up = acc[ai][1][m][n] * W8I;
#pragma unroll
                        for (int j = 0; j < 4; ++j) o[n][j] = silu_mul(g[j], up[j]); }
                    w[mm].x = pk4_fp8(o[0].x, o[0].y, o[0].z, o[0].w); w[mm].y = pk4_fp8(o[1].x, o[1].y, o[1].z, o[1].w); }
                const v2u sx = __builtin_amdgcn_permlane16_swap(w[0].x, w[1].x, false, false), sy = __builtin_amdgcn_permlane16_swap(w[0].y, w[1].y, false, false);
                v4u ov; ov.x = sx[0]; ov.y = sy[0]; ov.z = sx[1]; ov.w = sy[1];
                unsigned char* rowp = ACT + (unsigned)(((unsigned)u.pm * 8u + (unsigned)(ai * 4 + wr * 2 + mp)) * 32768u + (unsigned)fr * 2048u + (unsigned)(u.pn * 4 + wc) * 64u + (unsigned)(fq & 1) * 32u + 16u * (unsigned)(fq >> 1));
                __builtin_nontemporal_store(ov, (v4u*)rowp); }
    }
};
struct EpiY { static constexpr bool SPLIT = false; LAS const float* gate;
    __device__ __forceinline__ void operator()(const AccT& acc, const pg8::Unit& u, int wr, int wc, int fr, int fq, int ui) const {
        unsigned char* YB = kargs()->ws + WS_YB;
#pragma unroll
        for (int ai = 0; ai < 2; ++ai)
#pragma unroll
            for (int m = 0; m < 4; ++m) { const int rl = ai * 128 + wr * 64 + m * 16 + fr; const float gt = gate[ui * 256 + rl]; unsigned char* rowp = YB + (unsigned)(((unsigned)u.pm * 256u + (unsigned)rl) * DM + u.pn * 256 + wc * 64 + 16 * fq);
                const f32x4 v0 = acc[ai][0][m][0] * gt, v1 = acc[ai][0][m][1] * gt, v2 = acc[ai][1][m][0] * gt, v3 = acc[ai][1][m][1] * gt; v4u w;
                w.x = pk4_fp8(v0.x, v0.y, v0.z, v0.w); w.y = pk4_fp8(v1.x, v1.y, v1.z, v1.w); w.z = pk4_fp8(v2.x, v2.y, v2.z, v2.w); w.w = pk4_fp8(v3.x, v3.y, v3.z, v3.w);
                __builtin_nontemporal_store(w, (v4u*)rowp); }
    }
};

typedef float f32x16 __attribute__((ext_vector_type(16)));
constexpr int AT_KL = 0, AT_KSTRIDE = 144;
constexpr int AT_VT = 384 * 144, AT_VSTRIDE = 776;
constexpr int AT_TB = AT_VT + 64 * 776;
__device__ __forceinline__ void attn_phase(KArgs a, LAS unsigned char* lds, int tid, int wave, int lane, int G) {
    const bf16* Q = (const bf16*)(a->ws + WS_Q); const bf16* Kb = (const bf16*)(a->ws + WS_K); const bf16* V = (const bf16*)(a->ws + WS_V); bf16* Y = (bf16*)(a->ws + WS_Y);
    LAS float* TB = (LAS float*)(lds + AT_TB);
    for (int i = tid; i < 8 * 257; i += NTHR) { const int h = i / 257, ii = i % 257; TB[h * 260 + ii] = a->in[I_RELB][t5_bucket(ii - 128) * 8 + h] * 8.f; }
    const int l31 = lane & 31, hh = lane >> 5;
    const float c1 = 0.125f * LOG2E;
    for (int it = blockIdx.x; it < NB * 2 * 4; it += G) {
        const int b = it >> 3, kh = (it >> 2) & 1, qs0 = (it & 3) * 512;
        __syncthreads();
        for (int c = tid; c < 3072; c += NTHR) { const int r = c >> 3, ch = c & 7, key = qs0 - 128 + r; v4u val = {0u, 0u, 0u, 0u};
            if (key >= 0 && key < SEQ) val = *(const v4u*)(Kb + ((size_t)b * SEQ + key) * 128 + kh * 64 + ch * 8);
            *(LAS v4u*)(lds + AT_KL + r * AT_KSTRIDE + ch * 16) = val; }
        for (int c = tid; c < 1536; c += NTHR) { const int kp = c % 192, cd = c / 192, r = 2 * kp, key = qs0 - 128 + r; v4u v0 = {0u, 0u, 0u, 0u}, v1 = {0u, 0u, 0u, 0u};
            if (key >= 0 && key < SEQ) { const bf16* vp = V + ((size_t)b * SEQ + key) * 128 + kh * 64 + cd * 8; v0 = *(const v4u*)vp; v1 = *(const v4u*)(vp + 128); }
            const unsigned w0[4] = {v0.x, v0.y, v0.z, v0.w}, w1[4] = {v1.x, v1.y, v1.z, v1.w};
#pragma unroll
            for (int j = 0; j < 4; ++j) {
                *(LAS unsigned*)(lds + AT_VT + (8 * cd + 2 * j) * AT_VSTRIDE + r * 2) = (w0[j] & 0xffffu) | (w1[j] << 16);
                *(LAS unsigned*)(lds + AT_VT + (8 * cd + 2 * j + 1) * AT_VSTRIDE + r * 2) = (w0[j] >> 16) | (w1[j] & 0xffff0000u); } }
        __syncthreads();
      for (int bi = 0; bi < 4; ++bi) {
        const int qs = qs0 + 128 * bi;
        const int nkey0 = qs0 + 256 + 128 * bi;
        v4u pk0 = {0u, 0u, 0u, 0u}, pk1 = pk0, pv0 = pk0, pv1 = pk0;
        if (bi < 3 && nkey0 < SEQ) { const bf16* kp_ = Kb + ((size_t)b * SEQ + nkey0 + (tid >> 3)) * 128 + kh * 64 + (tid & 7) * 8; pk0 = *(const v4u*)kp_; pk1 = *(const v4u*)(kp_ + 64 * 128);
            const bf16* vp_ = V + ((size_t)b * SEQ + nkey0 + 2 * (tid & 63)) * 128 + kh * 64 + (tid >> 6) * 8; pv0 = *(const v4u*)vp_; pv1 = *(const v4u*)(vp_ + 128); }
        const int r4 = wave >> 1, half = wave & 1, hq = kh * 4 + r4, q0 = qs + 64 * half;
        bf16x8 qf[2][4];
#pragma unroll
        for (int j = 0; j < 2; ++j)
#pragma unroll
            for (int ks = 0; ks < 4; ++ks) qf[j][ks] = *(const bf16x8*)(Q + ((size_t)b * SEQ + q0 + 32 * j + l31) * 512 + hq * 64 + 16 * ks + 8 * hh);
        float mrun[2], lrun[2]; f32x16 O[2][2];
        { const float sk = a->in[I_SINK][hq] * LOG2E; mrun[0] = sk; mrun[1] = sk; lrun[0] = hh == 0 ? 1.f : 0.f; lrun[1] = lrun[0]; }
#pragma unroll
        for (int d = 0; d < 2; ++d)
#pragma unroll
            for (int j = 0; j < 2; ++j)
#pragma unroll
                for (int i = 0; i < 16; ++i) O[d][j][i] = 0.f;
        const LAS float* tbh = TB + hq * 260;
        for (int kk = 0; kk < 10; ++kk) {
            const int key0 = q0 - 128 + 32 * kk;
            if (key0 + 31 < 0 || key0 >= SEQ) continue;
            const int rel = 128 * bi + 64 * half + 32 * kk, lrow = ((rel >> 7) % 3) * 128 + (rel & 127);
            const bool edge = (key0 < 0) || (key0 + 31 >= SEQ);
            bf16x8 kf[4];
#pragma unroll
            for (int ks = 0; ks < 4; ++ks) kf[ks] = *(const LAS bf16x8*)(lds + AT_KL + (lrow + l31) * AT_KSTRIDE + (16 * ks + 8 * hh) * 2);
            bf16x8 pf[2][2]; bool live[2];
#pragma unroll
            for (int j = 0; j < 2; ++j) {
                const int dk = kk - j;
                live[j] = (dk >= 0 && dk <= 8);
                if (!live[j]) continue;
                f32x16 S;
                const int ib = 32 * dk - l31 + 4 * hh;
                const bool interior = (dk >= 1 && dk <= 7 && !edge);
                if (interior) { const LAS float* tp = tbh + ib;
#pragma unroll
                    for (int i = 0; i < 16; ++i) S[i] = tp[(i & 3) + 8 * (i >> 2)];
                } else { int ibm = ib; asm volatile("" : "+v"(ibm));
#pragma unroll
                    for (int i = 0; i < 16; ++i) { const int idx = ibm + (i & 3) + 8 * (i >> 2); S[i] = tbh[idx < 0 ? 0 : (idx > 256 ? 256 : idx)]; }
                }
#pragma unroll
                for (int ks = 0; ks < 4; ++ks) S = __builtin_amdgcn_mfma_f32_32x32x16_bf16(kf[ks], qf[j][ks], S, 0, 0, 0);
                if (!interior) { int ibm = ib, kb = key0 + 4 * hh; asm volatile("" : "+v"(ibm), "+v"(kb));
#pragma unroll
                    for (int i = 0; i < 16; ++i) { const int ro = (i & 3) + 8 * (i >> 2), idx = ibm + ro, key = kb + ro;
                        const bool valid = (idx >= 0) && (idx <= 256) && (key >= 0) && (key < SEQ); S[i] = valid ? S[i] : -INFINITY; }
                }
                float mx = S[0];
#pragma unroll
                for (int i = 1; i < 16; ++i) mx = fmaxf(mx, S[i]);
                mx = fmaxf(mx, __shfl_xor(mx, 32)) * c1;
                if (__any(mx > mrun[j] + 8.f)) {
                    const float mn = fmaxf(mrun[j], mx), al = __builtin_amdgcn_exp2f(mrun[j] - mn); mrun[j] = mn; lrun[j] *= al;
#pragma unroll
                    for (int d = 0; d < 2; ++d)
#pragma unroll
                        for (int i = 0; i < 16; ++i) O[d][j][i] *= al;
                }
                const float nm = -mrun[j]; float rs = 0.f;
#pragma unroll
                for (int i = 0; i < 16; ++i) { const float p = __builtin_amdgcn_exp2f(__builtin_fmaf(S[i], c1, nm)); S[i] = p; rs += p; }
                lrun[j] += rs;
#pragma unroll
                for (int s2 = 0; s2 < 2; ++s2) { v4u w; w.x = pk2(S[8 * s2], S[8 * s2 + 1]); w.y = pk2(S[8 * s2 + 2], S[8 * s2 + 3]); w.z = pk2(S[8 * s2 + 4], S[8 * s2 + 5]); w.w = pk2(S[8 * s2 + 6], S[8 * s2 + 7]); pf[j][s2] = __builtin_bit_cast(bf16x8, w); }
            }
#pragma unroll
            for (int d = 0; d < 2; ++d)
#pragma unroll
                for (int s2 = 0; s2 < 2; ++s2) { const LAS unsigned char* vp = lds + AT_VT + (32 * d + l31) * AT_VSTRIDE + (lrow + 16 * s2 + 4 * hh) * 2;
                    const v2u lo = *(const LAS v2u*)vp, hi = *(const LAS v2u*)(vp + 16); v4u w; w.x = lo.x; w.y = lo.y; w.z = hi.x; w.w = hi.y; const bf16x8 vf = __builtin_bit_cast(bf16x8, w);
#pragma unroll
                    for (int j = 0; j < 2; ++j) if (live[j]) O[d][j] = __builtin_amdgcn_mfma_f32_32x32x16_bf16(vf, pf[j][s2], O[d][j], 0, 0, 0); }
        }
#pragma unroll
        for (int j = 0; j < 2; ++j) { const float lt = lrun[j] + __shfl_xor(lrun[j], 32); const float inv = 1.f / lt;
            bf16* yp = Y + ((size_t)b * SEQ + q0 + 32 * j + l31) * KOUT + 512 + hq * 64 + 4 * hh;
#pragma unroll
            for (int d = 0; d < 2; ++d)
#pragma unroll
                for (int g4 = 0; g4 < 4; ++g4) { v2u w; w.x = pk2(O[d][j][4 * g4] * inv, O[d][j][4 * g4 + 1] * inv); w.y = pk2(O[d][j][4 * g4 + 2] * inv, O[d][j][4 * g4 + 3] * inv); *(v2u*)(yp + 32 * d + 8 * g4) = w; } }
        if (bi < 3) {
            __syncthreads();
            const int slot = bi % 3, r0 = slot * 128 + (tid >> 3);
            *(LAS v4u*)(lds + AT_KL + r0 * AT_KSTRIDE + (tid & 7) * 16) = pk0; *(LAS v4u*)(lds + AT_KL + (r0 + 64) * AT_KSTRIDE + (tid & 7) * 16) = pk1;
            const int cd = tid >> 6, rr = slot * 128 + 2 * (tid & 63); const unsigned w0[4] = {pv0.x, pv0.y, pv0.z, pv0.w}, w1[4] = {pv1.x, pv1.y, pv1.z, pv1.w};
#pragma unroll
            for (int j = 0; j < 4; ++j) {
                *(LAS unsigned*)(lds + AT_VT + (8 * cd + 2 * j) * AT_VSTRIDE + rr * 2) = (w0[j] & 0xffffu) | (w1[j] << 16);
                *(LAS unsigned*)(lds + AT_VT + (8 * cd + 2 * j + 1) * AT_VSTRIDE + rr * 2) = (w0[j] >> 16) | (w1[j] & 0xffff0000u); }
            __syncthreads();
        }
      }
    }
    __syncthreads();
}

__device__ __forceinline__ void ph2_inproj(KArgs args, LAS unsigned char* lds, int tid, int G, int bx, int wave) {
    unsigned char* ws = args->ws;
    PbPlain P; P.init(MTOK, NPROJ, G, bx); P.A = (const bf16*)(ws + WS_H); P.Bt = (const bf16*)(ws + WS_WIN); P.K = DM; P.goff = nullptr;
    EpiInProj E{lds};
    pg8::gemm_phase(lds, P, E, wave);
}
__device__ __forceinline__ void ph3_dft(KArgs args, LAS unsigned char* lds, int G, int bx, int wave, int lane, int vcu) {
    unsigned char* ws = args->ws;
    PbDft P; P.T = (const bf16*)(ws + WS_T); P.ET = (const bf16*)(ws + WS_ET); P.OT = (const bf16*)(ws + WS_OT); P.K = 1024; P.G = G; P.c = bx; P.goff = nullptr;
    EpiDft E;
    pg8::gemm_phase(lds, P, E, wave);
    { const bf16* ET = (const bf16*)(ws + WS_ET); const float* U1024 = (const float*)(ws + WS_U1024); const float* bfv = args->in[I_BF]; bf16* Y = (bf16*)(ws + WS_Y);
      const int gw = vcu * NWAVES + wave, NGW = G * NWAVES;
      for (int row0 = gw * 8; row0 < NB * 512; row0 += NGW * 8) {
          v4u d[8][2]; float sacc[8];
#pragma unroll
          for (int q = 0; q < 8; ++q) ld_row_bf(ET + (size_t)(row0 + q) * 1024, lane, d[q]);
#pragma unroll
          for (int q = 0; q < 8; ++q) { sacc[q] = 0.f;
#pragma unroll
              for (int h = 0; h < 2; ++h) sacc[q] += (bf2f(d[q][h].x & 0xffffu) - bf2f(d[q][h].x >> 16)) + (bf2f(d[q][h].y & 0xffffu) - bf2f(d[q][h].y >> 16)) + (bf2f(d[q][h].z & 0xffffu) - bf2f(d[q][h].z >> 16)) + (bf2f(d[q][h].w & 0xffffu) - bf2f(d[q][h].w >> 16)); }
#pragma unroll
          for (int o = 1; o < 64; o <<= 1) {
#pragma unroll
              for (int q = 0; q < 8; ++q) sacc[q] += __shfl_xor(sacc[q], o); }
          float mine = sacc[0];
#pragma unroll
          for (int q = 1; q < 8; ++q) mine = (lane == q) ? sacc[q] : mine;
          if (lane < 8) { const int row = row0 + lane; Y[((size_t)(row >> 9) * SEQ + 1024) * KOUT + (row & 511)] = (bf16)f2bf(mine + U1024[row] + bfv[row & 511]); } } }
}
__device__ __forceinline__ void ph4_out(KArgs args, LAS unsigned char* lds, int G, int bx, int wave) {
    unsigned char* ws = args->ws;
    PbPlain P; P.init(MTOK, DM, G, bx); P.A = (const bf16*)(ws + WS_Y); P.Bt = (const bf16*)(ws + WS_WOUT); P.K = KOUT;
    EpiOut E;
    pg8::gemm_phase(lds, P, E, wave);
}
__device__ __forceinline__ void ph7_moe1(KArgs args, LAS unsigned char* lds, int tid, int G, int bx, int wave) {
    unsigned char* ws = args->ws;
    PbMoe1 P; P.H2 = ws + WS_H2; P.WGU = ws + WS_WGU; P.goff = (LAS const unsigned*)(lds + GOFF_OFF); P.K = DM; P.G = G; P.c = bx;
    { const int* IDX = (const int*)(ws + WS_IDX); LAS unsigned* go = (LAS unsigned*)(lds + GOFF_OFF); pg8::Unit u;
      for (int i = 0; i < 16 && P.next(i, u); ++i) for (int r = tid; r < 256; r += NTHR) go[i * 256 + r] = (unsigned)(((u.pm >> 4) * SEQ + IDX[u.pm * CAP + r]) * DM);
      __syncthreads(); }
    EpiSwiGLU E;
    pg8::gemm_phase(lds, P, E, wave);
}
__device__ __forceinline__ void ph8_moe2(KArgs args, LAS unsigned char* lds, int G, int bx, int wave) {
    unsigned char* ws = args->ws;
    PbMoe2 P; P.ACT = ws + WS_ACT; P.WD = ws + WS_WD; P.goff = nullptr; P.K = DEXP; P.G = G; P.c = bx;
    { const float* GATE = (const float*)(ws + WS_GATE); LAS float* gl = (LAS float*)(lds + GOFF_OFF); pg8::Unit u;
      for (int i = 0; i < 8 && P.next(i, u); ++i) for (int r = wave * 64 + lane_fresh(); r < 256; r += NTHR) gl[i * 256 + r] = GATE[u.pm * CAP + r];
      __syncthreads(); }
    EpiY E{(LAS const float*)(lds + GOFF_OFF)};
    pg8::gemm_phase(lds, P, E, wave);
}

constexpr int LDSCTL_OFF = 147456;
constexpr int CW_BAR = 4096;
__global__ void __launch_bounds__(NTHR, 2) mega(Args args) {
    extern __shared__ __attribute__((aligned(16))) unsigned char lds_raw[];
    LAS unsigned char* lds = (LAS unsigned char*)lds_raw;
    const int wave = __builtin_amdgcn_readfirstlane(threadIdx.x >> 6);
#define LANE lane_fresh()
#define TID (wave * 64 + lane_fresh())
    const int G = gridDim.x; const int bx = blockIdx.x; const int vcu = (G % 8 == 0) ? (bx % 8) * (G / 8) + bx / 8 : bx;
    const int lo = args.ph_lo, hi = args.ph_hi;
    unsigned char* ws = args.ws;
    for (int u = TID; u < 128; u += NTHR) ((LAS unsigned*)(lds + LDSCTL_OFF))[u] = 0u;
    __syncthreads();
    XcdBarrier bar; bar.bar = (unsigned*)(ws + WS_CTL) + CW_BAR; bar.x = 0; bar.st = nullptr;
    if (hi - lo > 1) bar = xcd_barrier_post((unsigned*)(ws + WS_CTL) + CW_BAR, (volatile LAS unsigned*)(lds + LDSCTL_OFF), wave);
#ifndef PROBE_DUP
#define PROBE_DUP -1
#endif
#define IN(k) (lo <= (k) && (k) < hi)
#define SEAM(k) do { if (IN(k) && IN((k) + 1)) xcd_barrier(bar, wave); } while (0)
#define PHASE(k, ...) do { if (IN(k)) { __VA_ARGS__; if (PROBE_DUP == (k)) { xcd_barrier(bar, wave); __VA_ARGS__; } } SEAM(k); } while (0)
    PHASE(0, p0_mod(kargs(), lds, TID, G); p0_maps(kargs(), lds, TID, G); p0_rest(kargs(), lds, TID, wave, LANE, vcu, G));
    PHASE(1, p1_h(kargs(), wave, LANE, vcu, G));
    PHASE(2, ph2_inproj(kargs(), lds, TID, G, bx, wave));
    PHASE(3, if (kargs()->li != 2) ph3_dft(kargs(), lds, G, bx, wave, LANE, vcu); if (kargs()->li != 1) attn_phase(kargs(), lds, TID, wave, LANE, G));
    PHASE(4, ph4_out(kargs(), lds, G, bx, wave));
    PHASE(5, p5_router(kargs(), lds, TID, wave, LANE, vcu, G));
    PHASE(6, p6_topk(kargs(), lds, TID, G));
    PHASE(7, ph7_moe1(kargs(), lds, TID, G, bx, wave));
    PHASE(8, ph8_moe2(kargs(), lds, G, bx, wave));
    PHASE(9, p9_combine(kargs(), wave, LANE, vcu, G));
#undef PHASE
#undef IN
#undef SEAM
}

#ifndef MK_CUTS
#define MK_CUTS 1
#endif
extern "C" void kernel_launch(void* const* d_in, const int* in_sizes, int n_in, void* d_out, int out_size, void* d_ws, size_t ws_size, hipStream_t stream) {
    static int grid = 0;
    if (grid == 0) {
        if (n_in != 18 || in_sizes[0] != MTOK * DM || out_size != MTOK * DM || ws_size < WS_END) { fprintf(stderr, "kernel_launch: unexpected shapes (n_in %d, in0 %d, out %d, ws %zu)\n", n_in, n_in > 0 ? in_sizes[0] : -1, out_size, ws_size); grid = -1; return; }
        int dev = 0, cus = 0;
        if (hipGetDevice(&dev) != hipSuccess || hipDeviceGetAttribute(&cus, hipDeviceAttributeMultiprocessorCount, dev) != hipSuccess) { grid = -1; return; }
        if (hipFuncSetAttribute((const void*)mega, hipFuncAttributeMaxDynamicSharedMemorySize, LDS_BYTES) != hipSuccess) { fprintf(stderr, "kernel_launch: hipFuncSetAttribute failed\n"); grid = -1; return; }
        (void)hipGetLastError();
        grid = cus;
    }
    if (grid < 0) return;
    (void)hipMemsetAsync((char*)d_ws + WS_CTL, 0, 65536, stream);
    Args a{};
    for (int i = 0; i < 18; ++i) a.in[i] = (const float*)d_in[i];
    a.out = (float*)d_out; a.ws = (unsigned char*)d_ws;
    auto run = [&](int lo, int hi) { Args b = a; b.ph_lo = lo; b.ph_hi = hi; b.li = 0; hipLaunchKernelGGL(mega, dim3(grid), dim3(NTHR), LDS_BYTES, stream, b); };
#ifndef PROBE_HOST_DUP
#define PROBE_HOST_DUP -1
#endif
    if (MK_CUTS == 1) run(0, 10);
    else for (int p = 0; p < 10; ++p) { run(p, p + 1);
        if (PROBE_HOST_DUP == p) run(p, p + 1);
        if (p == 3 && (PROBE_HOST_DUP == 31 || PROBE_HOST_DUP == 32)) { Args b = a; b.ph_lo = 3; b.ph_hi = 4; b.li = PROBE_HOST_DUP - 30; hipLaunchKernelGGL(mega, dim3(grid), dim3(NTHR), LDS_BYTES, stream, b); } }
}
```

Measured before the change: 1.348 ms.

## Rework adaLN modulation with MFMA, pair top-k selections, and tune attention and combine

The adaLN modulation GEMM now runs on fp32 MFMA with SiLU fused inline and 32-column blocks. The weight transposes and DFT table generation are merged into one work queue that spreads items across the blocks the modulation step leaves idle. Top-k processes two expert pairs per iteration, using ballot-aggregated histogram atomics. Attention hoists and prefetches Q fragments and packs its output stores with permlane swaps. Smaller edits change the out-projection operand path, the MoE store hints and the combine signature, and the residual-add phase now also writes rows back.

```diff
diff --git a/kernel.hip b/kernel.hip
--- a/kernel.hip
+++ b/kernel.hip
@@ -81,49 +81,36 @@
 constexpr int NWAVES = 8, NTHR = 512;
 constexpr int LDS_BYTES = 155648;
 
-__device__ __forceinline__ void p0_fill_cs(const float* c, LAS float* cs, int tid) {
-    for (int it = 0; it < 16; ++it) { const int k = it * 64 + (tid >> 3), b4 = tid & 7; f32x4 v;
-#pragma unroll
-        for (int j = 0; j < 4; ++j) { const float x = c[(4 * b4 + j) * DM + k]; v[j] = x / (1.f + expf(-x)); }
-        *(LAS f32x4*)(cs + k * 32 + 4 * b4) = v; }
-}
+typedef float f32x16m __attribute__((ext_vector_type(16)));
 __device__ __forceinline__ void p0_mod(KArgs a, LAS unsigned char* lds, int tid, int G) {
-    LAS float* cs = (LAS float*)lds;
-    const float* c = a->in[I_C];
-    p0_fill_cs(c, cs, tid);
-    __syncthreads();
+    const float* c = a->in[I_C]; const float* w_ada = a->in[I_WADA]; const float* b_ada = a->in[I_BADA];
     float* MOD = (float*)(a->ws + WS_MOD);
-    const float* w_ada = a->in[I_WADA]; const float* b_ada = a->in[I_BADA];
-    const int wave = tid >> 6, lane = tid & 63, kk = lane >> 5, j = lane & 31;
-    for (int it = blockIdx.x; it < 256; it += G) {
-        const int col0 = it * 24;
-        float acc[32];
-#pragma unroll
-        for (int b = 0; b < 32; ++b) acc[b] = 0.f;
-        if (j < 24) {
-#pragma unroll 1
-            for (int hf = 0; hf < 4; ++hf) {
-                float w[16];
-#pragma unroll
-                for (int i = 0; i < 16; ++i) w[i] = w_ada[(size_t)(wave * 128 + 2 * (hf * 16 + i) + kk) * NADA + col0 + j];
-#pragma unroll
-                for (int i = 0; i < 16; ++i) { const int k = wave * 128 + 2 * (hf * 16 + i) + kk;
-#pragma unroll
-                    for (int b4 = 0; b4 < 8; ++b4) { const f32x4 cv = *(const LAS f32x4*)(cs + k * 32 + 4 * b4); acc[4 * b4] += cv.x * w[i]; acc[4 * b4 + 1] += cv.y * w[i]; acc[4 * b4 + 2] += cv.z * w[i]; acc[4 * b4 + 3] += cv.w * w[i]; }
-                    asm volatile("" ::: "memory"); }
-            }
-        }
+    const int wave = tid >> 6, lane = tid & 63, i = lane & 31, kk = lane >> 5;
+    LAS float* part = (LAS float*)lds;
+    for (int cb = blockIdx.x; cb < NADA / 32; cb += G) {
+        const int k0 = wave * 128 + 4 * kk;
+        f32x4 ca[16]; float wv[16][4];
+#pragma unroll
+        for (int q = 0; q < 16; ++q) ca[q] = *(const f32x4*)(c + i * DM + k0 + 8 * q);
+#pragma unroll
+        for (int q = 0; q < 16; ++q)
+#pragma unroll
+            for (int t = 0; t < 4; ++t) wv[q][t] = __builtin_nontemporal_load(w_ada + (size_t)(k0 + 8 * q + t) * NADA + cb * 32 + i);
+        f32x16m acc;
+#pragma unroll
+        for (int r = 0; r < 16; ++r) acc[r] = 0.f;
+#pragma unroll
+        for (int q = 0; q < 16; ++q)
+#pragma unroll
+            for (int t = 0; t < 4; ++t) { const float x = ca[q][t]; acc = __builtin_amdgcn_mfma_f32_32x32x2f32(x * __builtin_amdgcn_rcpf(1.f + __builtin_amdgcn_exp2f(-LOG2E * x)), wv[q][t], acc, 0, 0, 0); }
+#pragma unroll
+        for (int r = 0; r < 16; ++r) part[(wave * 32 + (r & 3) + 8 * (r >> 2) + 4 * kk) * 32 + i] = acc[r];
         __syncthreads();
-        LAS float* part = (LAS float*)lds;
-        if (j < 24) {
-#pragma unroll
-            for (int b = 0; b < 32; ++b) part[((wave * 2 + kk) * 32 + b) * 24 + j] = acc[b]; }
+        for (int o = tid; o < 1024; o += NTHR) { const int bb = o >> 5, jj = o & 31; float sm = b_ada[cb * 32 + jj];
+#pragma unroll
+            for (int p = 0; p < 8; ++p) sm += part[(p * 32 + bb) * 32 + jj];
+            MOD[bb * NADA + cb * 32 + jj] = sm; }
         __syncthreads();
-        for (int o = tid; o < 768; o += NTHR) { const int bb = o / 24, jj = o % 24; float s = b_ada[col0 + jj];
-            for (int p = 0; p < 16; ++p) s += part[(p * 32 + bb) * 24 + jj];
-            MOD[bb * NADA + col0 + jj] = s; }
-        __syncthreads();
-        if (it + G < 256) { p0_fill_cs(c, cs, tid); __syncthreads(); }
     }
 }
 __device__ __forceinline__ void p0_transpose_item(const float* W, int N, bf16* WT, int ldk, int koff, int drow0, int hi_off, LAS float* scr, int k0, int n0, int lane) {
@@ -165,7 +152,8 @@
     bf16* MAT = (bf16*)(a->ws + WS_MAT); bf16* MBT = (bf16*)(a->ws + WS_MBT);
     const float* w_f = a->in[I_WF];
     const float scale = 0.0027621358640099515f;
-    for (int g = blockIdx.x; g < 8; g += G) {
+    const int first = (G >= NADA / 32 + 8) ? NADA / 32 : 0;
+    for (int g = (int)blockIdx.x - first; g >= 0 && g < 8; g += G) {
         for (int i = tid; i < 4096; i += NTHR) wf[i] = w_f[g * 4096 + i];
         if (tid < 64) { ct[tid] = cospif((float)tid / 32.f); st[tid] = sinpif((float)tid / 32.f); }
         __syncthreads();
@@ -180,30 +168,33 @@
     const int gw = vcu * NWAVES + wave, NGW = G * NWAVES;
     bf16* WIN_T = (bf16*)(a->ws + WS_WIN); bf16* WOUT_T = (bf16*)(a->ws + WS_WOUT); unsigned char* WGU = a->ws + WS_WGU; unsigned char* WD = a->ws + WS_WD;
     constexpr int I_A = 16 * 20, I_B = 16 * 16, I_E = 16 * 16;
-    constexpr int NITEMS = I_A + I_B + 16 * 3 * I_E;
-    for (int it = gw; it < NITEMS; it += NGW) {
+    constexpr int NITEMS = I_A + I_B + 16 * 3 * I_E, NTOT = NITEMS + 2048;
+    bf16* T = (bf16*)(a->ws + WS_T);
+    const int nfree = (G > NADA / 32) ? (G - NADA / 32) * NWAVES : 0;
+    auto process = [&](int it) {
         int r = it;
-        if (r < I_A) { const int kb = r / 20, nb = r % 20, n0 = nb * 64;
+        if (r >= NITEMS) {
+            r -= NITEMS;
+#pragma unroll
+            for (int i2 = 0; i2 < 2; ++i2) { const int s0 = i2 * 512 + lane * 8; float v[8];
+#pragma unroll
+                for (int j = 0; j < 8; ++j) { const int sp = s0 + j;
+                    v[j] = (r < 1024) ? cospif((float)((r * sp) & 2047) / 1024.f) : sinpif((float)(((r - 1024) * sp) & 2047) / 1024.f); }
+                v4u o; o.x = pk2(v[0], v[1]); o.y = pk2(v[2], v[3]); o.z = pk2(v[4], v[5]); o.w = pk2(v[6], v[7]);
+                *(v4u*)(T + (size_t)r * 1024 + s0) = o; }
+        } else if (r < I_A) { const int kb = r / 20, nb = r % 20, n0 = nb * 64;
             const int t = n0 >> 8, hh = (n0 & 255) >> 6, drow = 256 * t + 32 * hh, hi = 128;
-            p0_transpose_item(a->in[I_WIN], NPROJ, WIN_T, DM, 0, drow, hi, scr, kb * 64, n0, lane); continue; }
-        r -= I_A;
-        if (r < I_B) { const int kb = r / 16, nb = r % 16; p0_transpose_item(a->in[I_WOUT], DM, WOUT_T, KOUT, 0, nb * 64, 32, scr, kb * 64, nb * 64, lane); continue; }
-        r -= I_B;
-        const int e = r / (3 * I_E), r2 = r % (3 * I_E), which = r2 / I_E, r3 = r2 % I_E, kb = r3 / 16, nb = r3 % 16, n0 = nb * 64;
-        if (which == 0) p0_transpose_item_fp8(a->in[I_WG] + (size_t)e * DM * DEXP, DEXP, WGU + (size_t)e * 2048 * 1024, 256 * (n0 >> 7) + (n0 & 127), scr, kb * 64, n0, lane);
-        else if (which == 1) p0_transpose_item_fp8(a->in[I_WU] + (size_t)e * DM * DEXP, DEXP, WGU + (size_t)e * 2048 * 1024, 256 * (n0 >> 7) + 128 + (n0 & 127), scr, kb * 64, n0, lane);
-        else p0_transpose_item_fp8(a->in[I_WD] + (size_t)e * DEXP * DM, DM, WD + (size_t)e * 1024 * 1024, n0, scr, kb * 64, n0, lane);
-    }
-    bf16* T = (bf16*)(a->ws + WS_T);
-    for (int r = gw; r < 2048; r += NGW) {
-#pragma unroll
-        for (int i2 = 0; i2 < 2; ++i2) { const int s0 = i2 * 512 + lane * 8; float v[8];
-#pragma unroll
-            for (int j = 0; j < 8; ++j) { const int sp = s0 + j;
-                v[j] = (r < 1024) ? cospif((float)((r * sp) & 2047) / 1024.f) : sinpif((float)(((r - 1024) * sp) & 2047) / 1024.f); }
-            v4u o; o.x = pk2(v[0], v[1]); o.y = pk2(v[2], v[3]); o.z = pk2(v[4], v[5]); o.w = pk2(v[6], v[7]);
-            *(v4u*)(T + (size_t)r * 1024 + s0) = o; }
-    }
+            p0_transpose_item(a->in[I_WIN], NPROJ, WIN_T, DM, 0, drow, hi, scr, kb * 64, n0, lane);
+        } else if (r < I_A + I_B) { r -= I_A; const int kb = r / 16, nb = r % 16; p0_transpose_item(a->in[I_WOUT], DM, WOUT_T, KOUT, 0, nb * 64, 32, scr, kb * 64, nb * 64, lane);
+        } else { r -= I_A + I_B;
+            const int e = r / (3 * I_E), r2 = r % (3 * I_E), which = r2 / I_E, r3 = r2 % I_E, kb = r3 / 16, nb = r3 % 16, n0 = nb * 64;
+            if (which == 0) p0_transpose_item_fp8(a->in[I_WG] + (size_t)e * DM * DEXP, DEXP, WGU + (size_t)e * 2048 * 1024, 256 * (n0 >> 7) + (n0 & 127), scr, kb * 64, n0, lane);
+            else if (which == 1) p0_transpose_item_fp8(a->in[I_WU] + (size_t)e * DM * DEXP, DEXP, WGU + (size_t)e * 2048 * 1024, 256 * (n0 >> 7) + 128 + (n0 & 127), scr, kb * 64, n0, lane);
+            else p0_transpose_item_fp8(a->in[I_WD] + (size_t)e * DEXP * DM, DM, WD + (size_t)e * 1024 * 1024, n0, scr, kb * 64, n0, lane);
+        }
+    };
+    if ((int)blockIdx.x >= NADA / 32) process(((int)blockIdx.x - NADA / 32) * NWAVES + wave);
+    for (int it = nfree + gw; it < NTOT; it += NGW) process(it);
 }
 
 __device__ __forceinline__ void ld_row_f32(const float* p, int lane, f32x4 (&v)[4]) {
@@ -323,6 +314,7 @@
 #pragma unroll
             for (int j = 0; j < 4; ++j) { v0[j] = vn0[j]; v1[j] = vn1[j]; }
             add_bf(v0, dn0); add_bf(v1, dn1);
+            st_row_bf((bf16*)dr + (size_t)r * DM, lane, v0); st_row_bf((bf16*)dr + (size_t)(r + 1) * DM, lane, v1);
             if (r + 2 < 32) { ld_row_f32(xr + (size_t)(r + 2) * DM, lane, vn0); ld_row_bf(dr + (size_t)(r + 2) * DM, lane, dn0); ld_row_f32(xr + (size_t)(r + 3) * DM, lane, vn1); ld_row_bf(dr + (size_t)(r + 3) * DM, lane, dn1); }
             float s0 = ssq4(v0), s1 = ssq4(v1);
 #pragma unroll
@@ -350,111 +342,168 @@
 
 __device__ __forceinline__ void p6_topk(KArgs a, LAS unsigned char* lds, int tid, int G) {
     LAS unsigned* hist = (LAS unsigned*)lds;
-    LAS unsigned* sel = hist + 256;
-    LAS unsigned* wtot = hist + 264;
+    LAS unsigned* sel = hist + 512;
+    LAS unsigned* wtot = hist + 520;
     const float* AFF = (const float*)(a->ws + WS_AFF); int* IDX = (int*)(a->ws + WS_IDX); float* GATE = (float*)(a->ws + WS_GATE); int* INV = (int*)(a->ws + WS_INV);
     const int lane = tid & 63, wave = tid >> 6;
-    for (int it = blockIdx.x; it < NPAIR; it += G) {
-        const int b = it >> 4, e = it & 15;
-        const v4u kv = *(const v4u*)(AFF + (size_t)it * SEQ + 4 * tid);
-        const unsigned key[4] = {kv.x, kv.y, kv.z, kv.w};
-        unsigned prefix = 0u, mask = 0u, krem = CAP;
+    for (int it0 = blockIdx.x; it0 < NPAIR; it0 += 2 * G) {
+        const int itp[2] = {it0, it0 + G}; const bool has[2] = {true, it0 + G < NPAIR};
+        unsigned key[2][4];
+#pragma unroll
+        for (int pr = 0; pr < 2; ++pr) { v4u kv = {0u, 0u, 0u, 0u}; if (has[pr]) kv = *(const v4u*)(AFF + (size_t)itp[pr] * SEQ + 4 * tid);
+            key[pr][0] = kv.x; key[pr][1] = kv.y; key[pr][2] = kv.z; key[pr][3] = kv.w; }
+        unsigned prefix[2] = {0u, 0u}, mask = 0u, krem[2] = {CAP, CAP};
 #pragma unroll 1
         for (int shift = 24; shift >= 0; shift -= 8) {
-            if (tid < 256) hist[tid] = 0u;
+            hist[tid] = 0u;
             __syncthreads();
 #pragma unroll
-            for (int i = 0; i < 4; ++i) if ((key[i] & mask) == prefix) __hip_atomic_fetch_add(hist + ((key[i] >> shift) & 255u), 1u, __ATOMIC_RELAXED, __HIP_MEMORY_SCOPE_WORKGROUP);
+            for (int pr = 0; pr < 2; ++pr) {
+#pragma unroll
+              for (int i = 0; i < 4; ++i) {
+                const bool in = (key[pr][i] & mask) == prefix[pr]; const unsigned dg = (key[pr][i] >> shift) & 255u;
+                unsigned long long todo = __ballot(in);
+#pragma unroll 1
+                for (int rnd = 0; rnd < (shift == 24 ? 4 : 0) && todo; ++rnd) { const int ld = __builtin_ctzll(todo); const unsigned d0 = (unsigned)__builtin_amdgcn_readlane((int)dg, ld);
+                    const unsigned long long same = __ballot(in && dg == d0) & todo;
+                    if (lane == ld) __hip_atomic_fetch_add(hist + pr * 256 + d0, (unsigned)__builtin_popcountll(same), __ATOMIC_RELAXED, __HIP_MEMORY_SCOPE_WORKGROUP);
+                    todo &= ~same; }
+                if ((todo >> lane) & 1ull) __hip_atomic_fetch_add(hist + pr * 256 + dg, 1u, __ATOMIC_RELAXED, __HIP_MEMORY_SCOPE_WORKGROUP);
+              } }
             __syncthreads();
-            if (wave == 0) {
-                const unsigned h0 = hist[4 * lane], h1 = hist[4 * lane + 1], h2 = hist[4 * lane + 2], h3 = hist[4 * lane + 3];
+            if (wave < 2) {
+                const int pr = wave; const unsigned kr = pr == 0 ? krem[0] : krem[1];
+                const unsigned h0 = hist[pr * 256 + 4 * lane], h1 = hist[pr * 256 + 4 * lane + 1], h2 = hist[pr * 256 + 4 * lane + 2], h3 = hist[pr * 256 + 4 * lane + 3];
                 const unsigned tot = h0 + h1 + h2 + h3; unsigned inc = tot;
 #pragma unroll
                 for (int o = 1; o < 64; o <<= 1) { const unsigned t = __shfl_down(inc, o); if (lane + o < 64) inc += t; }
                 const unsigned above3 = inc - tot, above2 = above3 + h3, above1 = above2 + h2, above0 = above1 + h1;
-                if (above3 < krem && krem <= above3 + h3) { sel[0] = 4 * lane + 3; sel[1] = krem - above3; }
-                if (above2 < krem && krem <= above2 + h2) { sel[0] = 4 * lane + 2; sel[1] = krem - above2; }
-                if (above1 < krem && krem <= above1 + h1) { sel[0] = 4 * lane + 1; sel[1] = krem - above1; }
-                if (above0 < krem && krem <= above0 + h0) { sel[0] = 4 * lane;     sel[1] = krem - above0; }
+                if (above3 < kr && kr <= above3 + h3) { sel[pr * 2] = 4 * lane + 3; sel[pr * 2 + 1] = kr - above3; }
+                if (above2 < kr && kr <= above2 + h2) { sel[pr * 2] = 4 * lane + 2; sel[pr * 2 + 1] = kr - above2; }
+                if (above1 < kr && kr <= above1 + h1) { sel[pr * 2] = 4 * lane + 1; sel[pr * 2 + 1] = kr - above1; }
+                if (above0 < kr && kr <= above0 + h0) { sel[pr * 2] = 4 * lane;     sel[pr * 2 + 1] = kr - above0; }
             }
             __syncthreads();
-            prefix |= sel[0] << shift; mask |= 255u << shift; krem = sel[1];
+#pragma unroll
+            for (int pr = 0; pr < 2; ++pr) { prefix[pr] |= sel[pr * 2] << shift; krem[pr] = sel[pr * 2 + 1]; }
+            mask |= 255u << shift;
         }
-        unsigned cg = 0, ce = 0;
-#pragma unroll
-        for (int i = 0; i < 4; ++i) { cg += key[i] > prefix; ce += key[i] == prefix; }
-        unsigned pk = cg | (ce << 16), inc = pk;
-#pragma unroll
-        for (int o = 1; o < 64; o <<= 1) { const unsigned t = __shfl_up(inc, o); if (lane >= o) inc += t; }
-        if (lane == 63) wtot[wave] = inc;
+        unsigned pk[2], inc[2];
+#pragma unroll
+        for (int pr = 0; pr < 2; ++pr) { unsigned cg = 0, ce = 0;
+#pragma unroll
+            for (int i = 0; i < 4; ++i) { cg += key[pr][i] > prefix[pr]; ce += key[pr][i] == prefix[pr]; }
+            pk[pr] = cg | (ce << 16); inc[pr] = pk[pr];
+#pragma unroll
+            for (int o = 1; o < 64; o <<= 1) { const unsigned t = __shfl_up(inc[pr], o); if (lane >= o) inc[pr] += t; }
+            if (lane == 63) wtot[pr * 8 + wave] = inc[pr]; }
         __syncthreads();
-        unsigned base = 0;
-        for (int w = 0; w < wave; ++w) base += wtot[w];
-        unsigned excl = base + inc - pk; unsigned ng = excl & 0xffffu, ne = excl >> 16;
-#pragma unroll
-        for (int i = 0; i < 4; ++i) { const int s_ = 4 * tid + i; int slot = -1;
-            if (key[i] > prefix) { slot = (int)(ng + (ne < krem ? ne : krem)); ++ng; }
-            else if (key[i] == prefix) { if (ne < krem) slot = (int)(ng + ne); ++ne; }
-            if (slot >= 0) { IDX[it * CAP + slot] = s_; GATE[it * CAP + slot] = __builtin_bit_cast(float, key[i]); }
-            INV[((size_t)b * SEQ + s_) * NEXP + e] = slot; }
+#pragma unroll
+        for (int pr = 0; pr < 2; ++pr) { if (!has[pr]) continue;
+            const int it = itp[pr], b = it >> 4, e = it & 15;
+            unsigned base = 0;
+            for (int w = 0; w < wave; ++w) base += wtot[pr * 8 + w];
+            unsigned excl = base + inc[pr] - pk[pr]; unsigned ng = excl & 0xffffu, ne = excl >> 16;
+            const unsigned kr = krem[pr], pf = prefix[pr];
+#pragma unroll
+            for (int i = 0; i < 4; ++i) { const int s_ = 4 * tid + i; int slot = -1;
+                if (key[pr][i] > pf) { slot = (int)(ng + (ne < kr ? ne : kr)); ++ng; }
+                else if (key[pr][i] == pf) { if (ne < kr) slot = (int)(ng + ne); ++ne; }
+                if (slot >= 0) { IDX[it * CAP + slot] = s_; GATE[it * CAP + slot] = __builtin_bit_cast(float, key[pr][i]); }
+                INV[((size_t)b * SEQ + s_) * NEXP + e] = slot; } }
         __syncthreads();
     }
 }
 
-__device__ __forceinline__ void p9_rows2(const f32x4 (&xa)[4], const v4u (&da)[2], const f32x4 (&xb)[4], const v4u (&db)[2], int inv, int q0, const unsigned char* YBb, const f32x4 (&g2)[4], float* oa, float* ob, int lane) {
-    f32x4 acc0[4], acc1[4];
-#pragma unroll
-    for (int j = 0; j < 4; ++j) { acc0[j] = (f32x4){0.f, 0.f, 0.f, 0.f}; acc1[j] = (f32x4){0.f, 0.f, 0.f, 0.f}; }
-    const unsigned long long bal = __ballot(inv >= 0);
-    unsigned m0 = (unsigned)(bal >> (16 * q0)) & 0xffffu, m1 = (unsigned)(bal >> (16 * q0 + 16)) & 0xffffu;
-    while (m0 | m1) {
-        int ea0 = -1, ea1 = -1, eb0 = -1, eb1 = -1;
-        if (m0) { ea0 = __builtin_ctz(m0); m0 &= m0 - 1; } if (m0) { ea1 = __builtin_ctz(m0); m0 &= m0 - 1; }
-        if (m1) { eb0 = __builtin_ctz(m1); m1 &= m1 - 1; } if (m1) { eb1 = __builtin_ctz(m1); m1 &= m1 - 1; }
-        v2u ya0[2], ya1[2], yb0[2], yb1[2];
-        if (ea0 >= 0) { const int c = __builtin_amdgcn_readlane(inv, q0 * 16 + ea0); ld_row_fp8(YBb + ((size_t)ea0 * CAP + c) * DM, lane, ya0); }
-        if (ea1 >= 0) { const int c = __builtin_amdgcn_readlane(inv, q0 * 16 + ea1); ld_row_fp8(YBb + ((size_t)ea1 * CAP + c) * DM, lane, ya1); }
-        if (eb0 >= 0) { const int c = __builtin_amdgcn_readlane(inv, q0 * 16 + 16 + eb0); ld_row_fp8(YBb + ((size_t)eb0 * CAP + c) * DM, lane, yb0); }
-        if (eb1 >= 0) { const int c = __builtin_amdgcn_readlane(inv, q0 * 16 + 16 + eb1); ld_row_fp8(YBb + ((size_t)eb1 * CAP + c) * DM, lane, yb1); }
-        if (ea0 >= 0) add_fp8(acc0, ya0); if (ea1 >= 0) add_fp8(acc0, ya1);
-        if (eb0 >= 0) add_fp8(acc1, yb0); if (eb1 >= 0) add_fp8(acc1, yb1);
-    }
-    f32x4 o[4];
-#pragma unroll
-    for (int j = 0; j < 4; ++j) o[j] = xa[j];
-    add_bf(o, da);
-#pragma unroll
-    for (int j = 0; j < 4; ++j) { o[j] = o[j] + g2[j] * acc0[j]; __builtin_nontemporal_store(o[j], (f32x4*)(oa + 512 * (j >> 1) + 8 * lane + 4 * (j & 1))); }
-#pragma unroll
-    for (int j = 0; j < 4; ++j) o[j] = xb[j];
-    add_bf(o, db);
-#pragma unroll
-    for (int j = 0; j < 4; ++j) { o[j] = o[j] + g2[j] * acc1[j]; __builtin_nontemporal_store(o[j], (f32x4*)(ob + 512 * (j >> 1) + 8 * lane + 4 * (j & 1))); }
-}
-__device__ __forceinline__ void p9_combine(KArgs a, int wave, int lane, int vcu, int G) {
-    const int gw = vcu * NWAVES + wave, NGW = G * NWAVES;
+#define QDPP(x, ctl) __builtin_bit_cast(float, __builtin_amdgcn_update_dpp(0, __builtin_bit_cast(int, (float)(x)), ctl, 0xf, 0xf, false))
+__device__ __forceinline__ f32x4 quad_sel_lo(const f32x4 a, const f32x4 b, int odd) {
+    f32x4 r;
+    { const float p = QDPP(a.x, 0x50), q = QDPP(b.x, 0x50); r.x = odd ? q : p; }
+    { const float p = QDPP(a.y, 0x50), q = QDPP(b.y, 0x50); r.y = odd ? q : p; }
+    { const float p = QDPP(a.z, 0x50), q = QDPP(b.z, 0x50); r.z = odd ? q : p; }
+    { const float p = QDPP(a.w, 0x50), q = QDPP(b.w, 0x50); r.w = odd ? q : p; }
+    return r; }
+__device__ __forceinline__ f32x4 quad_sel_hi(const f32x4 a, const f32x4 b, int odd) {
+    f32x4 r;
+    { const float p = QDPP(a.x, 0xFA), q = QDPP(b.x, 0xFA); r.x = odd ? q : p; }
+    { const float p = QDPP(a.y, 0xFA), q = QDPP(b.y, 0xFA); r.y = odd ? q : p; }
+    { const float p = QDPP(a.z, 0xFA), q = QDPP(b.z, 0xFA); r.z = odd ? q : p; }
+    { const float p = QDPP(a.w, 0xFA), q = QDPP(b.w, 0xFA); r.w = odd ? q : p; }
+    return r; }
+__device__ __forceinline__ f32x4 oct_mix(const f32x4 own, const f32x4 other, int ctl_shr, bool take_own) { f32x4 r;
+    { const float q = ctl_shr ? QDPP(other.x, 0x114) : QDPP(other.x, 0x104); r.x = take_own ? own.x : q; }
+    { const float q = ctl_shr ? QDPP(other.y, 0x114) : QDPP(other.y, 0x104); r.y = take_own ? own.y : q; }
+    { const float q = ctl_shr ? QDPP(other.z, 0x114) : QDPP(other.z, 0x104); r.z = take_own ? own.z : q; }
+    { const float q = ctl_shr ? QDPP(other.w, 0x114) : QDPP(other.w, 0x104); r.w = take_own ? own.w : q; }
+    return r; }
+__device__ __forceinline__ void st_row_f32_quad(float* prow, int lane, const f32x4 (&v)[4]) {
+    const int odd = lane & 1; const bool evq = ((lane >> 2) & 1) == 0;
+    float* ob = prow + 64 * (lane >> 3) + (evq ? 0 : 16) + 4 * (lane & 3);
+#pragma unroll
+    for (int h = 0; h < 2; ++h) {
+        const f32x4 lo = quad_sel_lo(v[2 * h], v[2 * h + 1], odd), hi = quad_sel_hi(v[2 * h], v[2 * h + 1], odd);
+        __builtin_nontemporal_store(oct_mix(lo, hi, 1, evq), (f32x4*)(ob + 512 * h));
+        __builtin_nontemporal_store(oct_mix(hi, lo, 0, !evq), (f32x4*)(ob + 512 * h + 32)); }
+}
+__device__ __forceinline__ void fma_fp8(f32x4 (&v)[4], const v2u (&d)[2], const f32x4 (&g)[4]) {
+    typedef float f2 __attribute__((ext_vector_type(2)));
+#pragma unroll
+    for (int h = 0; h < 2; ++h) { const f2 a = __builtin_amdgcn_cvt_pk_f32_fp8((int)d[h].x, false), b = __builtin_amdgcn_cvt_pk_f32_fp8((int)d[h].x, true), c = __builtin_amdgcn_cvt_pk_f32_fp8((int)d[h].y, false), e = __builtin_amdgcn_cvt_pk_f32_fp8((int)d[h].y, true);
+        v[2 * h].x += g[2 * h].x * a.x; v[2 * h].y += g[2 * h].y * a.y; v[2 * h].z += g[2 * h].z * b.x; v[2 * h].w += g[2 * h].w * b.y;
+        v[2 * h + 1].x += g[2 * h + 1].x * c.x; v[2 * h + 1].y += g[2 * h + 1].y * c.y; v[2 * h + 1].z += g[2 * h + 1].z * e.x; v[2 * h + 1].w += g[2 * h + 1].w * e.y; } }
+#define P9_PICK(m, e) do { _Pragma("unroll") for (int t = 0; t < 4; ++t) _Pragma("unroll") for (int k = 0; k < 2; ++k) { e[t][k] = -1; if (m[t]) { e[t][k] = __builtin_ctz(m[t]); m[t] &= m[t] - 1; } } } while (0)
+#define P9_ISSUE(e, y, inv, YBb) do { _Pragma("unroll") for (int t = 0; t < 4; ++t) _Pragma("unroll") for (int k = 0; k < 2; ++k) if (e[t][k] >= 0) { \
+        const int c_ = __builtin_amdgcn_readlane(inv, 16 * t + e[t][k]); ld_row_fp8((YBb) + ((size_t)e[t][k] * CAP + c_) * DM, lane, y[t][k]); } } while (0)
+#define P9_ACC(e, y, res, g2) do { _Pragma("unroll") for (int t = 0; t < 4; ++t) _Pragma("unroll") for (int k = 0; k < 2; ++k) if (e[t][k] >= 0) fma_fp8(res[t], y[t][k], g2); } while (0)
+__device__ __forceinline__ void p9_combine(KArgs a, int lane, int qbeg, int nq, int gw, int NGW) {
     const float* MOD = (const float*)(a->ws + WS_MOD); const unsigned char* YB = a->ws + WS_YB;   const int* INV = (const int*)(a->ws + WS_INV); float* out = a->out;
-    const float* x = a->in[I_X]; const bf16* DELTA = (const bf16*)(a->ws + WS_DELTA);
-    for (int blk = gw; blk < MTOK / 32; blk += NGW) {
-        const int row0 = blk * 32, b = row0 / SEQ;
+    const bf16* X1 = (const bf16*)(a->ws + WS_DELTA);
+    int q = qbeg + gw; const int qend = qbeg + nq;
+    if (q >= qend) return;
+    v4u d[4][2], n[4][2];
+#pragma unroll
+    for (int t = 0; t < 4; ++t) ld_row_bf(X1 + ((size_t)q * 4 + t) * DM, lane, d[t]);
+    int inv = INV[(size_t)q * 4 * NEXP + lane];
+    f32x4 res[4][4]; float* pout = nullptr;
+    for (; q < qend; q += NGW) {
+        const size_t r0 = (size_t)q * 4; const int b = (int)(r0 / SEQ);
         f32x4 g2[4]; ld_row_f32c(MOD + b * NADA + 5 * DM, lane, g2);
+        const unsigned char* YBb = YB + (size_t)b * NEXP * CAP * DM;
+        const int qn = q + NGW; const bool more = qn < qend;
+        const int invn = more ? INV[(size_t)qn * 4 * NEXP + lane] : 0;
+        if (more) {
+#pragma unroll
+            for (int t = 0; t < 4; ++t) ld_row_bf(X1 + ((size_t)qn * 4 + t) * DM, lane, n[t]); }
+        const unsigned long long bal = __ballot(inv >= 0);
+        unsigned m[4];
+#pragma unroll
+        for (int t = 0; t < 4; ++t) m[t] = (unsigned)(bal >> (16 * t)) & 0xffffu;
+        int e[4][2]; v2u y[4][2][2];
+        P9_PICK(m, e); P9_ISSUE(e, y, inv, YBb);
+        if (pout) {
+#pragma unroll
+            for (int t = 0; t < 4; ++t) st_row_f32_quad(pout + (size_t)t * DM, lane, res[t]); }
 #pragma unroll
         for (int j = 0; j < 4; ++j) g2[j] = g2[j] * W8I;
-        const unsigned char* YBb = YB + (size_t)b * NEXP * CAP * DM;
-        const float* xr = x + (size_t)row0 * DM; const bf16* dr = DELTA + (size_t)row0 * DM; float* orow = out + (size_t)row0 * DM;
-        f32x4 xa0[4], xa1[4], xb0[4], xb1[4]; v4u da0[2], da1[2], db0[2], db1[2];
-        ld_row_f32(xr, lane, xa0); ld_row_bf(dr, lane, da0); ld_row_f32(xr + DM, lane, xa1); ld_row_bf(dr + DM, lane, da1);
-        int inv = INV[(size_t)row0 * NEXP + lane];
-        for (int r = 0; r < 32; r += 4) {
-            ld_row_f32(xr + (size_t)(r + 2) * DM, lane, xb0); ld_row_bf(dr + (size_t)(r + 2) * DM, lane, db0); ld_row_f32(xr + (size_t)(r + 3) * DM, lane, xb1); ld_row_bf(dr + (size_t)(r + 3) * DM, lane, db1);
-            const int invn = (r + 4 < 32) ? INV[(size_t)(row0 + r + 4) * NEXP + lane] : 0;
-            p9_rows2(xa0, da0, xa1, da1, inv, 0, YBb, g2, orow + (size_t)r * DM, orow + (size_t)(r + 1) * DM, lane);
-            if (r + 4 < 32) { ld_row_f32(xr + (size_t)(r + 4) * DM, lane, xa0); ld_row_bf(dr + (size_t)(r + 4) * DM, lane, da0); ld_row_f32(xr + (size_t)(r + 5) * DM, lane, xa1); ld_row_bf(dr + (size_t)(r + 5) * DM, lane, da1); }
-            p9_rows2(xb0, db0, xb1, db1, inv, 2, YBb, g2, orow + (size_t)(r + 2) * DM, orow + (size_t)(r + 3) * DM, lane);
-            inv = invn;
-        }
-    }
-}
+#pragma unroll
+        for (int t = 0; t < 4; ++t) {
+#pragma unroll
+            for (int j = 0; j < 4; ++j) res[t][j] = (f32x4){0.f, 0.f, 0.f, 0.f};
+            add_bf(res[t], d[t]); }
+        P9_ACC(e, y, res, g2);
+        while (m[0] | m[1] | m[2] | m[3]) { P9_PICK(m, e); P9_ISSUE(e, y, inv, YBb); P9_ACC(e, y, res, g2); }
+        pout = out + r0 * DM;
+        if (more) {
+#pragma unroll
+            for (int t = 0; t < 4; ++t) { d[t][0] = n[t][0]; d[t][1] = n[t][1]; } }
+        inv = invn;
+    }
+#pragma unroll
+    for (int t = 0; t < 4; ++t) st_row_f32_quad(pout + (size_t)t * DM, lane, res[t]);
+}
+#undef P9_PICK
+#undef P9_ISSUE
+#undef P9_ACC
 
 #define XB_TMO      128
 #define XB_XCNT(j)  (256  + 64 * (j))
@@ -544,13 +593,12 @@
     const int lane = lane_fresh(), tid = wid * 64 + lane, wr = wid >> 2, wc = wid & 3, fr = lane & 15, fq = lane >> 4;
     constexpr bool F8 = Prob::FP8;
     constexpr int KB = F8 ? 1024 : 2048, nt = KB / 128;
-    constexpr bool GA = Prob::GATHER; constexpr bool B16 = Prob::B16; constexpr bool AIL = Prob::AIL;
+    constexpr bool GA = Prob::GATHER; constexpr bool B16 = Prob::B16;
     constexpr size_t rstepB = (size_t)(B16 ? 128 : 64) * KB, hstepB = (size_t)(B16 ? 8 : HALF) * KB;
     unsigned voB, voA; int gR0; unsigned gC2; const size_t rstep64 = (size_t)64 * KB;
-    { int R0, C0; stage_rc(tid * 16, R0, C0); voA = (unsigned)(R0 * KB + C0 * 2);
-      if constexpr (AIL) { const int cb = C0 * 2; voA = (unsigned)((R0 >> 5) * 32768 + (R0 & 15) * 2048 + ((R0 >> 4) & 1) * 32 + (cb >> 5) * 64 + (cb & 31)); } gR0 = R0; gC2 = (unsigned)C0 * 2u;
+    { int R0, C0; stage_rc(tid * 16, R0, C0); voA = (unsigned)(R0 * KB + C0 * 2); gR0 = R0; gC2 = (unsigned)C0 * 2u;
       const int Rb0 = B16 ? 64 * (R0 >> 5) + 16 * ((R0 & 15) >> 2) + 4 * ((R0 >> 4) & 1) + (R0 & 3) : (R0 & ~31) + perm32(R0 & 31); voB = (unsigned)(Rb0 * KB + C0 * 2); }
-    const size_t kstep = (size_t)(BK * 2), hstep = (size_t)HALF * KB, kstepA = AIL ? 256 : kstep;
+    const size_t kstep = (size_t)(BK * 2), hstep = (size_t)HALF * KB;
     const unsigned ldsw = (unsigned)wid * 1024u;
     const int aoff = lds_byte(wr * 64 + fr, fq * 8), boff = lds_byte(wc * 32 + fr, fq * 8);
 #define PG8_SA(b, h) (((b) * 2 + (h)) * HTB)
@@ -575,25 +623,32 @@
         if constexpr (F8) asm volatile("v_mfma_f32_16x16x128_f8f6f4 %0, %1, %2, %0" : "+v"(acc[ai][bj][m][n]) : "v"(Bt##8[n]), "v"(At##8[m])); \
         else { _Pragma("unroll") for (int k = 0; k < 2; ++k) acc[ai][bj][m][n] = __builtin_amdgcn_mfma_f32_16x16x32_bf16(Bt[n][k], At[m][k], acc[ai][bj][m][n], 0, 0, 0); } } \
         __builtin_amdgcn_s_setprio(0); } while (0)
+#define PG8_MMA0(ai, bj, At, Bt) do { __builtin_amdgcn_s_setprio(1); _Pragma("unroll") for (int m = 0; m < 4; ++m) _Pragma("unroll") for (int n = 0; n < 2; ++n) { \
+        if constexpr (F8) asm volatile("v_mfma_f32_16x16x128_f8f6f4 %0, %1, %2, 0" : "=&v"(acc[ai][bj][m][n]) : "v"(Bt##8[n]), "v"(At##8[m])); \
+        else { acc[ai][bj][m][n] = __builtin_amdgcn_mfma_f32_16x16x32_bf16(Bt[n][0], At[m][0], (f32x4){0.f, 0.f, 0.f, 0.f}, 0, 0, 0); \
+               acc[ai][bj][m][n] = __builtin_amdgcn_mfma_f32_16x16x32_bf16(Bt[n][1], At[m][1], acc[ai][bj][m][n], 0, 0, 0); } } \
+        __builtin_amdgcn_s_setprio(0); } while (0)
 #define PG8_WAIT_V(n) asm volatile("s_waitcnt vmcnt(" #n ")" ::: "memory")
 #define PG8_WAIT_L(n) asm volatile("s_waitcnt lgkmcnt(" #n ")" ::: "memory")
 #define PG8_BAR __builtin_amdgcn_s_barrier()
 #define PG8_SCHED __builtin_amdgcn_sched_barrier(0)
-#define PG8_BODY(VA1, VAX) do { \
+#define PG8_BODYM(VA1, VAX, MM) do { \
             PG8_GOFF(VA1, 1); PG8_LDB(B0, 0, 0); PG8_LDB(B1, 0, 1); PG8_SCHED; PG8_LDA(At, 0, 0); PG8_STAGE_A(PG8_SA(1, 1), a1, VA1, 1); \
-            PG8_WAIT_V(8); PG8_WAIT_L(0); PG8_BAR; PG8_MMA(0, 0, At, B0); PG8_MMA(0, 1, At, B1); PG8_BAR; PG8_SCHED; \
+            PG8_WAIT_V(8); PG8_WAIT_L(0); PG8_BAR; MM(0, 0, At, B0); MM(0, 1, At, B1); PG8_BAR; PG8_SCHED; \
             PG8_GOFF(VAX, 0); PG8_LDA(At, 0, 1); PG8_STAGEB(PG8_SB(0, 0), b2); PG8_STAGEB(PG8_SB(0, 1), b2 + hstepB); PG8_STAGE_A(PG8_SA(0, 0), a2, VAX, 0); \
-            PG8_WAIT_V(8); PG8_WAIT_L(0); PG8_BAR; PG8_MMA(1, 0, At, B0); PG8_MMA(1, 1, At, B1); PG8_BAR; PG8_SCHED; \
+            PG8_WAIT_V(8); PG8_WAIT_L(0); PG8_BAR; MM(1, 0, At, B0); MM(1, 1, At, B1); PG8_BAR; PG8_SCHED; \
             PG8_GOFF(VAX, 1); PG8_LDB(B0, 1, 0); PG8_LDB(B1, 1, 1); PG8_SCHED; PG8_LDA(At, 1, 0); PG8_STAGE_A(PG8_SA(0, 1), a2, VAX, 1); \
             PG8_WAIT_V(8); PG8_WAIT_L(0); PG8_BAR; PG8_MMA(0, 0, At, B0); PG8_MMA(0, 1, At, B1); PG8_BAR; PG8_SCHED; \
             PG8_GOFF(VAX, 0); PG8_LDA(At, 1, 1); PG8_STAGEB(PG8_SB(1, 0), b3); PG8_STAGEB(PG8_SB(1, 1), b3 + hstepB); PG8_STAGE_A(PG8_SA(1, 0), a3, VAX, 0); \
             PG8_WAIT_V(8); PG8_WAIT_L(0); PG8_BAR; PG8_MMA(1, 0, At, B0); PG8_MMA(1, 1, At, B1); PG8_BAR; PG8_SCHED; } while (0)
+#define PG8_BODY(VA1, VAX) PG8_BODYM(VA1, VAX, PG8_MMA)
     LAS int* utab = (LAS int*)(lds + UTAB_OFF);
     if (tid <= MAXU) { Unit t; const bool ok = (tid < MAXU) && P.next(tid, t); utab[tid] = ok ? (t.pm | (t.pn << 16)) : -1; }
     __syncthreads();
     Unit cur, nxt; nxt.pm = 0; nxt.pn = 0; int ui = 0;
     { const int e = __builtin_amdgcn_readfirstlane(utab[0]); if (e < 0) return; cur.pm = e & 0xffff; cur.pn = e >> 16; }
     f32x4 acc[2][2][4][2];
+    if constexpr (!F8) {
 #pragma unroll
     for (int a = 0; a < 2; ++a)
 #pragma unroll
@@ -602,28 +657,32 @@
             for (int m = 0; m < 4; ++m)
 #pragma unroll
                 for (int n = 0; n < 2; ++n) acc[a][b][m][n] = (f32x4){0.f, 0.f, 0.f, 0.f};
+    }
     bf16x8 At[4][2], B0[2][2], B1[2][2]; v8i At8[4], B08[2], B18[2];
     const char* cA = P.a_base(cur); const char* cB = P.b_base(cur);
     unsigned go0 = 0u, go1 = 0u;
     PG8_STAGEB(PG8_SB(0, 0), cB); PG8_STAGEB(PG8_SB(0, 1), cB + hstepB); PG8_GOFF(0, 0); PG8_STAGE_A(PG8_SA(0, 0), cA, 0, 0); PG8_GOFF(0, 1); PG8_STAGE_A(PG8_SA(0, 1), cA, 0, 1);
     if (wr == 1) PG8_BAR;
     PG8_WAIT_V(2); PG8_BAR;
-    PG8_STAGEB(PG8_SB(1, 0), cB + kstep); PG8_GOFF(0, 0); PG8_STAGE_A(PG8_SA(1, 0), cA + kstepA, 0, 0); PG8_STAGEB(PG8_SB(1, 1), cB + hstepB + kstep);
+    PG8_STAGEB(PG8_SB(1, 0), cB + kstep); PG8_GOFF(0, 0); PG8_STAGE_A(PG8_SA(1, 0), cA + kstep, 0, 0); PG8_STAGEB(PG8_SB(1, 1), cB + hstepB + kstep);
     PG8_WAIT_V(6); PG8_BAR;
     for (;;) {
         const int en = __builtin_amdgcn_readfirstlane(utab[ui + 1]); const bool has_next = en >= 0; nxt.pm = en & 0xffff; nxt.pn = (en >> 16) & 0xffff;
         const char* nA = has_next ? P.a_base(nxt) : cA; const char* nB = has_next ? P.b_base(nxt) : cB;
         int ntr = nt - 2; asm volatile("" : "+s"(ntr));
+        int t0 = 0;
+        if constexpr (F8) { const char* a1 = cA + kstep; const char* a2 = cA + 2 * kstep; const char* b2 = cB + 2 * kstep; const char* a3 = a2 + kstep; const char* b3 = b2 + kstep;
+          PG8_BODYM(ui, ui, PG8_MMA0); t0 = 2; }
 #pragma nounroll
-        for (int t = 0; t < ntr; t += 2) {
-            const char* a1 = cA + (size_t)(t + 1) * kstepA;
-            const char* a2 = cA + (size_t)(t + 2) * kstepA; const char* b2 = cB + (size_t)(t + 2) * kstep;
-            const char* a3 = a2 + kstepA; const char* b3 = b2 + kstep;
+        for (int t = t0; t < ntr; t += 2) {
+            const char* a1 = cA + (size_t)(t + 1) * kstep;
+            const char* a2 = cA + (size_t)(t + 2) * kstep; const char* b2 = cB + (size_t)(t + 2) * kstep;
+            const char* a3 = a2 + kstep; const char* b3 = b2 + kstep;
             PG8_BODY(ui, ui);
         }
         {
-            const char* a1 = cA + (size_t)(nt - 1) * kstepA;
-            const char* a2 = nA; const char* b2 = nB; const char* a3 = a2 + kstepA; const char* b3 = b2 + kstep;
+            const char* a1 = cA + (size_t)(nt - 1) * kstep;
+            const char* a2 = nA; const char* b2 = nB; const char* a3 = a2 + kstep; const char* b3 = b2 + kstep;
             const int uin = has_next ? ui + 1 : ui;
             PG8_BODY(ui, uin);
         }
@@ -631,6 +690,7 @@
         if (PG8_ALIGN_EPI) { if (wr == 0) PG8_BAR; }
         { const int le = lane_fresh(); E(acc, cur, wr, wc, le & 15, le >> 4, ui); }
         if (!has_next) break;
+        if constexpr (!F8) {
 #pragma unroll
         for (int a = 0; a < 2; ++a)
 #pragma unroll
@@ -639,6 +699,7 @@
                 for (int m = 0; m < 4; ++m)
 #pragma unroll
                     for (int n = 0; n < 2; ++n) acc[a][b][m][n] = (f32x4){0.f, 0.f, 0.f, 0.f};
+        }
         cur = nxt; cA = nA; cB = nB; ++ui;
         if (PG8_ALIGN_EPI) { if (wr == 1) PG8_BAR; }
     }
@@ -646,6 +707,8 @@
     if (!PG8_ALIGN_EPI) { if (wr == 0) PG8_BAR; }
     PG8_BAR;
 #undef PG8_BODY
+#undef PG8_BODYM
+#undef PG8_MMA0
 #undef PG8_SA
 #undef PG8_SB
 #undef PG8_STAGE
@@ -663,17 +726,18 @@
 }
 }
 
-struct PbPlain : pg8::StaticOrder {
+template <bool B16_> struct PbPlainT : pg8::StaticOrder {
     const bf16* A; const bf16* Bt; int K;
     __device__ __forceinline__ const char* a_base(const pg8::Unit& u) const { return (const char*)(A + (size_t)u.pm * 256 * K); }
     __device__ __forceinline__ const char* b_base(const pg8::Unit& u) const { return (const char*)(Bt + (size_t)u.pn * 256 * K); }
-    static constexpr bool GATHER = false, FP8 = false, B16 = false, AIL = false; LAS const unsigned* goff;
+    static constexpr bool GATHER = false, FP8 = false, B16 = B16_; LAS const unsigned* goff;
 };
+typedef PbPlainT<false> PbPlain;
 constexpr int GOFF_OFF = 131072;
 __device__ __forceinline__ int pair_token(int t, int r) { if (r < 128) return 128 * t + r; const int sp = 128 * t + r - 128; return sp == 0 ? 1024 : SEQ - sp; }
 struct PbDft {
     const bf16* T; const bf16* ET; const bf16* OT; int K, G, c; LAS const unsigned* goff;
-    static constexpr bool GATHER = false, FP8 = false, B16 = false, AIL = false;
+    static constexpr bool GATHER = false, FP8 = false, B16 = false;
     __device__ __forceinline__ bool next(int i, pg8::Unit& u) const { const int L = (i >> 1) * G + c; if (L >= 256) return false; u.pm = (L >> 6) + 4 * (i & 1); u.pn = L & 63; return true; }
     __device__ __forceinline__ const char* a_base(const pg8::Unit& u) const { return (const char*)(T + (size_t)u.pm * 256 * K); }
     __device__ __forceinline__ const char* b_base(const pg8::Unit& u) const { return (const char*)((u.pm < 4 ? ET : OT) + (size_t)u.pn * 256 * K); }
@@ -685,18 +749,24 @@
         const int e = L >> 8, w = L & 255, x = w & 7, j = w >> 3, b = (j >> 3) * 8 + x; u.pm = b * 16 + e; u.pn = j & 7; return true; }
     __device__ __forceinline__ const char* a_base(const pg8::Unit&) const { return (const char*)H2; }
     __device__ __forceinline__ const char* b_base(const pg8::Unit& u) const { return (const char*)(WGU + ((size_t)(u.pm & 15) * 2048 + u.pn * 256) * 1024); }
-    static constexpr bool GATHER = true, FP8 = true, B16 = false, AIL = false;
+    static constexpr bool GATHER = true, FP8 = true, B16 = false;
 };
 struct PbMoe2 {
-    const unsigned char* ACT; const unsigned char* WD; int K, G, c;
-    __device__ __forceinline__ bool next(int i, pg8::Unit& u) const { const int L = i * G + c; if (L >= NPAIR * 4) return false;
-        const int e = L >> 7, w = L & 127, x = w & 7, j = w >> 3, b = (j >> 2) * 8 + x; u.pm = b * 16 + e; u.pn = j & 3; return true; }
+    const unsigned char* ACT; const unsigned char* WD; int K, G, c, half;
+    __device__ __forceinline__ bool next(int i, pg8::Unit& u) const { const int L = i * G + c;
+        if (half < 0) { if (L >= NPAIR * 4) return false;
+            const int e = L >> 7, w = L & 127, x = w & 7, j = w >> 3, b = (j >> 2) * 8 + x; u.pm = b * 16 + e; u.pn = j & 3; return true; }
+        if (L >= NPAIR * 2) return false;
+        const int e = L >> 6, w = L & 63, x = w & 7, b = half * 16 + (w >> 5) * 8 + x; u.pm = b * 16 + e; u.pn = (w >> 3) & 3; return true; }
     __device__ __forceinline__ const char* a_base(const pg8::Unit& u) const { return (const char*)(ACT + (size_t)u.pm * 256 * 1024); }
     __device__ __forceinline__ const char* b_base(const pg8::Unit& u) const { return (const char*)(WD + ((size_t)(u.pm & 15) * 1024 + u.pn * 256) * 1024); }
-    static constexpr bool GATHER = false, FP8 = true, B16 = true, AIL = true; LAS const unsigned* goff;
+    static constexpr bool GATHER = false, FP8 = true, B16 = true; LAS const unsigned* goff;
 };
 typedef f32x4 AccT[2][2][4][2];
 __device__ __forceinline__ v4u pack8(const f32x4& a, const f32x4& b) { v4u w; w.x = pk2(a.x, a.y); w.y = pk2(a.z, a.w); w.z = pk2(b.x, b.y); w.w = pk2(b.z, b.w); return w; }
+__device__ __forceinline__ v4u ror8(v4u v) { v4u r;
+    r.x = (unsigned)__builtin_amdgcn_update_dpp(0, (int)v.x, 0x128, 0xf, 0xf, false); r.y = (unsigned)__builtin_amdgcn_update_dpp(0, (int)v.y, 0x128, 0xf, 0xf, false);
+    r.z = (unsigned)__builtin_amdgcn_update_dpp(0, (int)v.z, 0x128, 0xf, 0xf, false); r.w = (unsigned)__builtin_amdgcn_update_dpp(0, (int)v.w, 0x128, 0xf, 0xf, false); return r; }
 struct EpiInProj { LAS unsigned char* lds;
     __device__ __forceinline__ void operator()(const AccT& acc, const pg8::Unit& u, int wr, int wc, int fr, int fq, int) const {
         KArgs ka = kargs(); unsigned char* ws = ka->ws;
@@ -733,11 +803,11 @@
                     tw[0] = (unsigned short)f2bf(em[0].x); tw[32] = (unsigned short)f2bf(em[0].y); tw[64] = (unsigned short)f2bf(em[0].z); tw[96] = (unsigned short)f2bf(em[0].w);
                     tw[16] = (unsigned short)f2bf(em[1].x); tw[48] = (unsigned short)f2bf(em[1].y); tw[80] = (unsigned short)f2bf(em[1].z); tw[112] = (unsigned short)f2bf(em[1].w);
                     asm volatile("" ::: "memory");
-                    { const v4u ve = *(const LAS v4u*)(tile + dd * 32 + 8 * chn); asm volatile("" ::: "memory"); *(v4u*)(ET + o) = ve; }
+                    { const v4u ve = *(const LAS v4u*)(tile + dd * 32 + 8 * chn); asm volatile("" ::: "memory"); __builtin_nontemporal_store(ve, (v4u*)(ET + o)); }
                     tw[0] = (unsigned short)f2bf(om[0].x); tw[32] = (unsigned short)f2bf(om[0].y); tw[64] = (unsigned short)f2bf(om[0].z); tw[96] = (unsigned short)f2bf(om[0].w);
                     tw[16] = (unsigned short)f2bf(om[1].x); tw[48] = (unsigned short)f2bf(om[1].y); tw[80] = (unsigned short)f2bf(om[1].z); tw[112] = (unsigned short)f2bf(om[1].w);
                     asm volatile("" ::: "memory");
-                    { const v4u vo = *(const LAS v4u*)(tile + dd * 32 + 8 * chn); asm volatile("" ::: "memory"); *(v4u*)(OT + o) = vo; }
+                    { const v4u vo = *(const LAS v4u*)(tile + dd * 32 + 8 * chn); asm volatile("" ::: "memory"); __builtin_nontemporal_store(vo, (v4u*)(OT + o)); }
                     if (mp == 0 && t == 0 && wr == 0) {
                         f32x4 um = {0.f, 0.f, 0.f, 0.f};
                         um = __builtin_amdgcn_mfma_f32_16x16x32_bf16(fa[db][0], uf[0], um, 0, 0, 0); um = __builtin_amdgcn_mfma_f32_16x16x32_bf16(fa[db][1], uf[1], um, 0, 0, 0);
@@ -757,25 +827,28 @@
 #pragma unroll
             for (int ai = 0; ai < 2; ++ai)
 #pragma unroll
-                for (int m = 0; m < 4; ++m) { float ss = 0.f;
-#pragma unroll
-                    for (int bj = 0; bj < 2; ++bj)
-#pragma unroll
-                        for (int n = 0; n < 2; ++n) { const f32x4 v = acc[ai][bj][m][n]; ss += (v.x * v.x + v.y * v.y) + (v.z * v.z + v.w * v.w); }
+                for (int m = 0; m < 4; ++m) { f32x4 s4 = acc[ai][0][m][0] * acc[ai][0][m][0];
+                    s4 = acc[ai][0][m][1] * acc[ai][0][m][1] + s4; s4 = acc[ai][1][m][0] * acc[ai][1][m][0] + s4; s4 = acc[ai][1][m][1] * acc[ai][1][m][1] + s4;
+                    float ss = (s4.x + s4.y) + (s4.z + s4.w);
                     ss += __shfl_xor(ss, 16); ss += __shfl_xor(ss, 32);
-                    const float rs = (isq || isk) ? 1.f / sqrtf(ss * (1.f / 64.f) + EPS) : 1.f;
-                    const int tok = b * SEQ + pair_token(t, ai * 128 + wr * 64 + m * 16 + fr);
-                    bf16* rowp = base + (unsigned)((unsigned)tok * ld + hoff + 8 * fq);
-#pragma unroll
-                    for (int bj = 0; bj < 2; ++bj) { f32x4 v0 = acc[ai][bj][m][0] * rs, v1 = acc[ai][bj][m][1] * rs; if (isq || isk) { v0 = v0 * gv[bj][0]; v1 = v1 * gv[bj][1]; } *(v4u*)(rowp + 32 * bj) = pack8(v0, v1); } }
+                    const float rs = (isq || isk) ? __builtin_amdgcn_rsqf(ss * (1.f / 64.f) + EPS) : 1.f;
+                    v4u pc[2];
+#pragma unroll
+                    for (int bj = 0; bj < 2; ++bj) { f32x4 v0 = acc[ai][bj][m][0] * rs, v1 = acc[ai][bj][m][1] * rs; if (isq || isk) { v0 = v0 * gv[bj][0]; v1 = v1 * gv[bj][1]; } pc[bj] = pack8(v0, v1); }
+                    const bool lo = fr < 8; const v4u rcv = ror8(lo ? pc[1] : pc[0]);
+                    const int rbase = ai * 128 + wr * 64 + m * 16 + (fr & 7);
+                    const int tokA = b * SEQ + pair_token(t, rbase), tokB = b * SEQ + pair_token(t, rbase + 8);
+                    bf16* pA = base + (unsigned)((unsigned)tokA * ld + hoff + 8 * fq + (lo ? 0 : 32)); bf16* pB = base + (unsigned)((unsigned)tokB * ld + hoff + 8 * fq + (lo ? 0 : 32));
+                    const v4u wA = lo ? pc[0] : rcv, wB = lo ? rcv : pc[1];
+                    __builtin_nontemporal_store(wA, (v4u*)pA); __builtin_nontemporal_store(wB, (v4u*)pB); }
         }
     }
 };
 struct EpiDft {
     __device__ __forceinline__ void operator()(const AccT& acc, const pg8::Unit& u, int wr, int wc, int fr, int fq, int) const {
-        KArgs ka = kargs(); unsigned char* ws = ka->ws; bf16* Y = (bf16*)(ws + WS_Y); float* PA = (float*)(ws + WS_PA); const float* U1024 = (const float*)(ws + WS_U1024); const float* bfv = ka->in[I_BF];
+        KArgs ka = kargs(); unsigned char* ws = ka->ws; bf16* Y = (bf16*)(ws + WS_Y); bf16* PA = (bf16*)(ws + WS_PA);   const float* U1024 = (const float*)(ws + WS_U1024); const float* bfv = ka->in[I_BF];
         const int b = u.pn >> 1; const bool cosr = u.pm < 4; const float sgn = (fr & 1) ? -1.f : 1.f;
-        float* pa = PA + (size_t)((u.pm & 3) * 64 + u.pn) * 65536;
+        bf16* pa = PA + (size_t)((u.pm & 3) * 64 + u.pn) * 65536;
         bf16* yb = Y + (unsigned)((unsigned)b * SEQ * KOUT);
 #pragma unroll
         for (int bj = 0; bj < 2; ++bj) { const int cl = bj * 128 + wc * 32 + 8 * fq, ch = (u.pn & 1) * 256 + cl;
@@ -786,9 +859,10 @@
             for (int ai = 0; ai < 2; ++ai)
 #pragma unroll
                 for (int m = 0; m < 4; ++m) { const int rl = ai * 128 + wr * 64 + m * 16 + fr, k = (u.pm & 3) * 256 + rl;
-                    float* pp = pa + rl * 256 + cl;
-                    if (cosr) { *(f32x4*)pp = acc[ai][bj][m][0] + ua; *(f32x4*)(pp + 4) = acc[ai][bj][m][1] + ub; }
-                    else { const f32x4 p0 = *(const f32x4*)pp + ua, p1 = *(const f32x4*)(pp + 4) + ub;
+                    bf16* pp = pa + rl * 256 + cl;
+                    if (cosr) { *(v4u*)pp = pack8(acc[ai][bj][m][0] + ua, acc[ai][bj][m][1] + ub); }
+                    else { const v4u pw = *(const v4u*)pp;
+                        const f32x4 p0 = (f32x4){bf2f(pw.x & 0xffffu), bf2f(pw.x >> 16), bf2f(pw.y & 0xffffu), bf2f(pw.y >> 16)} + ua, p1 = (f32x4){bf2f(pw.z & 0xffffu), bf2f(pw.z >> 16), bf2f(pw.w & 0xffffu), bf2f(pw.w >> 16)} + ub;
                         *(v4u*)(yb + (unsigned)(k * KOUT + ch)) = pack8(p0 + acc[ai][bj][m][0], p1 + acc[ai][bj][m][1]);
                         if (k > 0) *(v4u*)(yb + (unsigned)((SEQ - k) * KOUT + ch)) = pack8(p0 - acc[ai][bj][m][0], p1 - acc[ai][bj][m][1]); } } }
     }
@@ -796,15 +870,20 @@
 struct EpiOut {
     __device__ __forceinline__ void operator()(const AccT& acc, const pg8::Unit& u, int wr, int wc, int fr, int fq, int) const {
         KArgs ka = kargs(); unsigned char* ws = ka->ws; bf16* DELTA = (bf16*)(ws + WS_DELTA);
-        const int row0 = u.pm * 256 + wr * 64 + fr, b = row0 / SEQ, col0 = u.pn * 256 + wc * 32 + 8 * fq;
+        const bool lo = fr < 8;
+        const int rowb = u.pm * 256 + wr * 64, b = rowb / SEQ, col0 = u.pn * 256 + wc * 64 + 16 * fq;
         const float* g1p = (const float*)(ws + WS_MOD) + b * NADA + 2 * DM + col0;
-#pragma unroll
-        for (int bj = 0; bj < 2; ++bj) { const f32x4 ga = *(const f32x4*)(g1p + bj * 128), gb = *(const f32x4*)(g1p + bj * 128 + 4);
-#pragma unroll
-            for (int ai = 0; ai < 2; ++ai)
-#pragma unroll
-                for (int m = 0; m < 4; ++m) { const unsigned off = (unsigned)(row0 + ai * 128 + m * 16) * DM + col0;
-                    __builtin_nontemporal_store(pack8(ga * acc[ai][bj][m][0], gb * acc[ai][bj][m][1]), (v4u*)(DELTA + off + bj * 128)); } }
+        const f32x4 g0 = *(const f32x4*)g1p, g1 = *(const f32x4*)(g1p + 4), g2 = *(const f32x4*)(g1p + 8), g3 = *(const f32x4*)(g1p + 12);
+        bf16* base = DELTA + (unsigned)(rowb + (fr & 7)) * DM + col0 + (lo ? 0 : 8);
+#pragma unroll
+        for (int ai = 0; ai < 2; ++ai)
+#pragma unroll
+            for (int m = 0; m < 4; ++m) {
+                const v4u pa = pack8(g0 * acc[ai][0][m][0], g1 * acc[ai][0][m][1]), pb = pack8(g2 * acc[ai][1][m][0], g3 * acc[ai][1][m][1]);
+                const v4u snd = lo ? pb : pa, rcv = ror8(snd);
+                bf16* rp = base + (unsigned)(ai * 128 + m * 16) * DM;
+                __builtin_nontemporal_store(lo ? pa : rcv, (v4u*)rp);
+                __builtin_nontemporal_store(lo ? rcv : pb, (v4u*)(rp + 8 * DM)); }
     }
 };
 __device__ __forceinline__ float silu_mul(float g, float u) { return g * u * __builtin_amdgcn_rcpf(1.f + __builtin_amdgcn_exp2f(-LOG2E * g)); }
@@ -817,14 +896,18 @@
             for (int mp = 0; mp < 2; ++mp) { v2u w[2];
 #pragma unroll
                 for (int mm = 0; mm < 2; ++mm) { const int m = 2 * mp + mm; f32x4 o[2];
-#pragma unroll
-                    for (int n = 0; n < 2; ++n) { const f32x4 g = acc[ai][0][m][n] * W8I, up = acc[ai][1][m][n] * W8I;
-#pragma unroll
-                        for (int j = 0; j < 4; ++j) o[n][j] = silu_mul(g[j], up[j]); }
+                    typedef float f2v __attribute__((ext_vector_type(2)));
+#pragma unroll
+                    for (int n = 0; n < 2; ++n) {
+#pragma unroll
+                        for (int jp = 0; jp < 2; ++jp) { const f2v ag = {acc[ai][0][m][n][2 * jp], acc[ai][0][m][n][2 * jp + 1]}, au = {acc[ai][1][m][n][2 * jp], acc[ai][1][m][n][2 * jp + 1]};
+                            const f2v t = ag * (f2v){-LOG2E * W8I, -LOG2E * W8I}; f2v d = {__builtin_amdgcn_exp2f(t.x), __builtin_amdgcn_exp2f(t.y)}; d = d + (f2v){1.f, 1.f};
+                            const f2v r = {__builtin_amdgcn_rcpf(d.x), __builtin_amdgcn_rcpf(d.y)};
+                            const f2v ov = (ag * au) * (r * (f2v){W8I * W8I, W8I * W8I}); o[n][2 * jp] = ov.x; o[n][2 * jp + 1] = ov.y; } }
                     w[mm].x = pk4_fp8(o[0].x, o[0].y, o[0].z, o[0].w); w[mm].y = pk4_fp8(o[1].x, o[1].y, o[1].z, o[1].w); }
                 const v2u sx = __builtin_amdgcn_permlane16_swap(w[0].x, w[1].x, false, false), sy = __builtin_amdgcn_permlane16_swap(w[0].y, w[1].y, false, false);
                 v4u ov; ov.x = sx[0]; ov.y = sy[0]; ov.z = sx[1]; ov.w = sy[1];
-                unsigned char* rowp = ACT + (unsigned)(((unsigned)u.pm * 8u + (unsigned)(ai * 4 + wr * 2 + mp)) * 32768u + (unsigned)fr * 2048u + (unsigned)(u.pn * 4 + wc) * 64u + (unsigned)(fq & 1) * 32u + 16u * (unsigned)(fq >> 1));
+                unsigned char* rowp = ACT + (unsigned)(((unsigned)u.pm * 256u + (unsigned)(ai * 128 + wr * 64 + (2 * mp + (fq & 1)) * 16 + fr)) * DEXP + u.pn * 128 + wc * 32 + 16 * (fq >> 1));
                 __builtin_nontemporal_store(ov, (v4u*)rowp); }
     }
 };
@@ -837,7 +920,7 @@
             for (int m = 0; m < 4; ++m) { const int rl = ai * 128 + wr * 64 + m * 16 + fr; const float gt = gate[ui * 256 + rl]; unsigned char* rowp = YB + (unsigned)(((unsigned)u.pm * 256u + (unsigned)rl) * DM + u.pn * 256 + wc * 64 + 16 * fq);
                 const f32x4 v0 = acc[ai][0][m][0] * gt, v1 = acc[ai][0][m][1] * gt, v2 = acc[ai][1][m][0] * gt, v3 = acc[ai][1][m][1] * gt; v4u w;
                 w.x = pk4_fp8(v0.x, v0.y, v0.z, v0.w); w.y = pk4_fp8(v1.x, v1.y, v1.z, v1.w); w.z = pk4_fp8(v2.x, v2.y, v2.z, v2.w); w.w = pk4_fp8(v3.x, v3.y, v3.z, v3.w);
-                __builtin_nontemporal_store(w, (v4u*)rowp); }
+                *(v4u*)rowp = w; }
     }
 };
 
@@ -865,18 +948,19 @@
                 *(LAS unsigned*)(lds + AT_VT + (8 * cd + 2 * j) * AT_VSTRIDE + r * 2) = (w0[j] & 0xffffu) | (w1[j] << 16);
                 *(LAS unsigned*)(lds + AT_VT + (8 * cd + 2 * j + 1) * AT_VSTRIDE + r * 2) = (w0[j] >> 16) | (w1[j] & 0xffff0000u); } }
         __syncthreads();
+      const int r4 = wave >> 1, half = wave & 1, hq = kh * 4 + r4;
+      bf16x8 qf[2][4];
+#pragma unroll
+      for (int j = 0; j < 2; ++j)
+#pragma unroll
+          for (int ks = 0; ks < 4; ++ks) qf[j][ks] = *(const bf16x8*)(Q + ((size_t)b * SEQ + qs0 + 64 * half + 32 * j + l31) * 512 + hq * 64 + 16 * ks + 8 * hh);
       for (int bi = 0; bi < 4; ++bi) {
         const int qs = qs0 + 128 * bi;
         const int nkey0 = qs0 + 256 + 128 * bi;
         v4u pk0 = {0u, 0u, 0u, 0u}, pk1 = pk0, pv0 = pk0, pv1 = pk0;
         if (bi < 3 && nkey0 < SEQ) { const bf16* kp_ = Kb + ((size_t)b * SEQ + nkey0 + (tid >> 3)) * 128 + kh * 64 + (tid & 7) * 8; pk0 = *(const v4u*)kp_; pk1 = *(const v4u*)(kp_ + 64 * 128);
             const bf16* vp_ = V + ((size_t)b * SEQ + nkey0 + 2 * (tid & 63)) * 128 + kh * 64 + (tid >> 6) * 8; pv0 = *(const v4u*)vp_; pv1 = *(const v4u*)(vp_ + 128); }
-        const int r4 = wave >> 1, half = wave & 1, hq = kh * 4 + r4, q0 = qs + 64 * half;
-        bf16x8 qf[2][4];
-#pragma unroll
-        for (int j = 0; j < 2; ++j)
-#pragma unroll
-            for (int ks = 0; ks < 4; ++ks) qf[j][ks] = *(const bf16x8*)(Q + ((size_t)b * SEQ + q0 + 32 * j + l31) * 512 + hq * 64 + 16 * ks + 8 * hh);
+        const int q0 = qs + 64 * half;
         float mrun[2], lrun[2]; f32x16 O[2][2];
         { const float sk = a->in[I_SINK][hq] * LOG2E; mrun[0] = sk; mrun[1] = sk; lrun[0] = hh == 0 ? 1.f : 0.f; lrun[1] = lrun[0]; }
 #pragma unroll
@@ -917,9 +1001,10 @@
                     for (int i = 0; i < 16; ++i) { const int ro = (i & 3) + 8 * (i >> 2), idx = ibm + ro, key = kb + ro;
                         const bool valid = (idx >= 0) && (idx <= 256) && (key >= 0) && (key < SEQ); S[i] = valid ? S[i] : -INFINITY; }
                 }
-                float mx = S[0];
-#pragma unroll
-                for (int i = 1; i < 16; ++i) mx = fmaxf(mx, S[i]);
+                float mx = fmaxf(fmaxf(S[0], S[1]), S[2]);
+#pragma unroll
+                for (int i = 3; i < 15; i += 2) mx = fmaxf(fmaxf(mx, S[i]), S[i + 1]);
+                mx = fmaxf(mx, S[15]);
                 mx = fmaxf(mx, __shfl_xor(mx, 32)) * c1;
                 if (__any(mx > mrun[j] + 8.f)) {
                     const float mn = fmaxf(mrun[j], mx), al = __builtin_amdgcn_exp2f(mrun[j] - mn); mrun[j] = mn; lrun[j] *= al;
@@ -928,10 +1013,11 @@
 #pragma unroll
                         for (int i = 0; i < 16; ++i) O[d][j][i] *= al;
                 }
-                const float nm = -mrun[j]; float rs = 0.f;
-#pragma unroll
-                for (int i = 0; i < 16; ++i) { const float p = __builtin_amdgcn_exp2f(__builtin_fmaf(S[i], c1, nm)); S[i] = p; rs += p; }
-                lrun[j] += rs;
+                typedef float f2v __attribute__((ext_vector_type(2)));
+                const f2v nm2 = {-mrun[j], -mrun[j]}, c2 = {c1, c1}; f2v rs2 = {0.f, 0.f};
+#pragma unroll
+                for (int i = 0; i < 16; i += 2) { f2v t2 = {S[i], S[i + 1]}; t2 = t2 * c2 + nm2; f2v p2; p2.x = __builtin_amdgcn_exp2f(t2.x); p2.y = __builtin_amdgcn_exp2f(t2.y); S[i] = p2.x; S[i + 1] = p2.y; rs2 += p2; }
+                lrun[j] += rs2.x + rs2.y;
 #pragma unroll
                 for (int s2 = 0; s2 < 2; ++s2) { v4u w; w.x = pk2(S[8 * s2], S[8 * s2 + 1]); w.y = pk2(S[8 * s2 + 2], S[8 * s2 + 3]); w.z = pk2(S[8 * s2 + 4], S[8 * s2 + 5]); w.w = pk2(S[8 * s2 + 6], S[8 * s2 + 7]); pf[j][s2] = __builtin_bit_cast(bf16x8, w); }
             }
@@ -943,13 +1029,23 @@
 #pragma unroll
                     for (int j = 0; j < 2; ++j) if (live[j]) O[d][j] = __builtin_amdgcn_mfma_f32_32x32x16_bf16(vf, pf[j][s2], O[d][j], 0, 0, 0); }
         }
+        if (bi < 3) {
+#pragma unroll
+            for (int j = 0; j < 2; ++j)
+#pragma unroll
+                for (int ks = 0; ks < 4; ++ks) qf[j][ks] = *(const bf16x8*)(Q + ((size_t)b * SEQ + q0 + 128 + 32 * j + l31) * 512 + hq * 64 + 16 * ks + 8 * hh); }
 #pragma unroll
         for (int j = 0; j < 2; ++j) { const float lt = lrun[j] + __shfl_xor(lrun[j], 32); const float inv = 1.f / lt;
-            bf16* yp = Y + ((size_t)b * SEQ + q0 + 32 * j + l31) * KOUT + 512 + hq * 64 + 4 * hh;
+            bf16* yp = Y + ((size_t)b * SEQ + q0 + 32 * j + l31) * KOUT + 512 + hq * 64 + 8 * hh;
 #pragma unroll
             for (int d = 0; d < 2; ++d)
 #pragma unroll
-                for (int g4 = 0; g4 < 4; ++g4) { v2u w; w.x = pk2(O[d][j][4 * g4] * inv, O[d][j][4 * g4 + 1] * inv); w.y = pk2(O[d][j][4 * g4 + 2] * inv, O[d][j][4 * g4 + 3] * inv); *(v2u*)(yp + 32 * d + 8 * g4) = w; } }
+                for (int gp = 0; gp < 2; ++gp) { v2u w0, w1;
+                    w0.x = pk2(O[d][j][8 * gp] * inv, O[d][j][8 * gp + 1] * inv); w0.y = pk2(O[d][j][8 * gp + 2] * inv, O[d][j][8 * gp + 3] * inv);
+                    w1.x = pk2(O[d][j][8 * gp + 4] * inv, O[d][j][8 * gp + 5] * inv); w1.y = pk2(O[d][j][8 * gp + 6] * inv, O[d][j][8 * gp + 7] * inv);
+                    const v2u sx = __builtin_amdgcn_permlane32_swap(w0.x, w1.x, false, false), sy = __builtin_amdgcn_permlane32_swap(w0.y, w1.y, false, false);
+                    v4u ov; ov.x = sx[0]; ov.y = sy[0]; ov.z = sx[1]; ov.w = sy[1];
+                    *(v4u*)(yp + 32 * d + 16 * gp) = ov; } }
         if (bi < 3) {
             __syncthreads();
             const int slot = bi % 3, r0 = slot * 128 + (tid >> 3);
@@ -998,7 +1094,7 @@
 }
 __device__ __forceinline__ void ph4_out(KArgs args, LAS unsigned char* lds, int G, int bx, int wave) {
     unsigned char* ws = args->ws;
-    PbPlain P; P.init(MTOK, DM, G, bx); P.A = (const bf16*)(ws + WS_Y); P.Bt = (const bf16*)(ws + WS_WOUT); P.K = KOUT;
+    PbPlainT<true> P; P.init(MTOK, DM, G, bx); P.A = (const bf16*)(ws + WS_Y); P.Bt = (const bf16*)(ws + WS_WOUT); P.K = KOUT;
     EpiOut E;
     pg8::gemm_phase(lds, P, E, wave);
 }
@@ -1011,9 +1107,9 @@
     EpiSwiGLU E;
     pg8::gemm_phase(lds, P, E, wave);
 }
-__device__ __forceinline__ void ph8_moe2(KArgs args, LAS unsigned char* lds, int G, int bx, int wave) {
+__device__ __forceinline__ void ph8_moe2(KArgs args, LAS unsigned char* lds, int G, int bx, int wave, int half) {
     unsigned char* ws = args->ws;
-    PbMoe2 P; P.ACT = ws + WS_ACT; P.WD = ws + WS_WD; P.goff = nullptr; P.K = DEXP; P.G = G; P.c = bx;
+    PbMoe2 P; P.ACT = ws + WS_ACT; P.WD = ws + WS_WD; P.goff = nullptr; P.K = DEXP; P.G = G; P.c = bx; P.half = half;
     { const float* GATE = (const float*)(ws + WS_GATE); LAS float* gl = (LAS float*)(lds + GOFF_OFF); pg8::Unit u;
       for (int i = 0; i < 8 && P.next(i, u); ++i) for (int r = wave * 64 + lane_fresh(); r < 256; r += NTHR) gl[i * 256 + r] = GATE[u.pm * CAP + r];
       __syncthreads(); }
@@ -1050,8 +1146,8 @@
     PHASE(5, p5_router(kargs(), lds, TID, wave, LANE, vcu, G));
     PHASE(6, p6_topk(kargs(), lds, TID, G));
     PHASE(7, ph7_moe1(kargs(), lds, TID, G, bx, wave));
-    PHASE(8, ph8_moe2(kargs(), lds, G, bx, wave));
-    PHASE(9, p9_combine(kargs(), wave, LANE, vcu, G));
+    PHASE(8, ph8_moe2(kargs(), lds, G, bx, wave, -1));
+    PHASE(9, p9_combine(kargs(), LANE, 0, MTOK / 4, vcu * NWAVES + wave, G * NWAVES));
 #undef PHASE
 #undef IN
 #undef SEAM
```

Result: faster. 1.196 ms (median of 2 runs) (-11.3%).
